# Performance work log

Measured on AMD Instinct MI355X. Metric: run time of the kernel, lower is better.

## Reference

```python
"""Hybrid parallel-head-group backbone block (DEPTH layers) for a flow-matching generator over latent tokens.

Inputs:  x (BATCH, SEQ, D_MODEL) noisy latent tokens on a grid of width GRID_W (row = t // GRID_W, col = t % GRID_W);
         c (BATCH, D_MODEL) conditioning vector; ctx (BATCH, CTX_LEN, D_MODEL) un-noised context prefix tokens;
         c_ctx (D_MODEL,) learned modulation vector used for the context tokens; per-layer weights stacked on a
         leading DEPTH axis.
Output:  latent stream (BATCH, SEQ, D_MODEL) after the final RMSNorm.

Each layer: adaLN-modulated RMSNorm -> one combined input projection whose columns are partitioned among four
parallel head groups (bidirectional gated DeltaNet | windowed GQA with sink | chunked spatial-gating MLP |
bidirectional mLSTM) -> concatenation over head groups -> one output projection -> gated residual; then an
adaLN-modulated squared-ReLU MLP with gated residual. Context and latent tokens share all weights.
"""
import math
import jax
import jax.numpy as jnp
from jax import lax

D_MODEL = 1024
BATCH = 8
SEQ = 2048
DEPTH = 4

CTX_LEN = 256
GRID_W = 64
HEAD_DIM = 64
D_MIX = D_MODEL
GROUP_W = D_MIX // 4
N_GROUP_HEADS = GROUP_W // HEAD_DIM
N_DIR = 2
NORM_EPS = 1e-6
N_MOD = 6
GDN_HEADS = N_GROUP_HEADS
GDN_CONV = 5
GDN_CHUNK = 64
SWA_Q_HEADS = N_GROUP_HEADS
SWA_KV_HEADS = 2
SWA_WINDOW = 128
SWA_BLOCK = 128
ROPE_THETA = 10000.0
GMLP_GROUPS = N_GROUP_HEADS
GMLP_CHUNK = 128
MLSTM_HEADS = N_GROUP_HEADS
MLSTM_CHUNK = 64
D_FF = 4 * D_MODEL

IN_SPLITS = (GROUP_W, GROUP_W, GROUP_W, GROUP_W, N_DIR * GDN_HEADS, N_DIR * GDN_HEADS,
             GROUP_W, SWA_KV_HEADS * HEAD_DIM, SWA_KV_HEADS * HEAD_DIM,
             GROUP_W, GROUP_W,
             GROUP_W, GROUP_W, GROUP_W, GROUP_W, N_DIR * MLSTM_HEADS, N_DIR * MLSTM_HEADS)
D_IN = sum(IN_SPLITS)


def rmsnorm(x, w):
    xf = x.astype(jnp.float32)
    y = xf * lax.rsqrt(jnp.mean(xf * xf, axis=-1, keepdims=True) + NORM_EPS)
    return (y * w.astype(jnp.float32)).astype(x.dtype)


def l2norm(x):
    xf = x.astype(jnp.float32)
    return xf * lax.rsqrt(jnp.sum(xf * xf, axis=-1, keepdims=True) + NORM_EPS)


def heads(t, n):
    return t.reshape(t.shape[:-1] + (n, t.shape[-1] // n))


def split_cols(z):
    out, start = [], 0
    for size in IN_SPLITS:
        out.append(z[..., start:start + size])
        start += size
    return out


def modulate(h, shift, scale):
    return h * (1 + scale) + shift


def dwconv_centred(x, w):
    k, ch = w.shape
    return lax.conv_general_dilated(x, w[:, None, :].astype(x.dtype), window_strides=(1,),
                                    padding=[(k // 2, k // 2)], dimension_numbers=('NWC', 'WIO', 'NWC'),
                                    feature_group_count=ch)


def to_chunks(t, chunk):
    bsz, length, h = t.shape[:3]
    t = t.astype(jnp.float32).reshape((bsz, length // chunk, chunk, h) + t.shape[3:])
    return jnp.moveaxis(t, (1, 3), (0, 2))


def from_chunks(t):
    t = jnp.moveaxis(t, (0, 2), (1, 3))
    return t.reshape((t.shape[0], t.shape[1] * t.shape[2]) + t.shape[3:])


def gdn_scan(q, k, v, g, beta, state):
    '''Chunked gated delta rule. q,k (B,L,H,dk) l2-normalised, v (B,L,H,dv), g log-decay (B,L,H),
    beta (B,L,H), state (B,H,dk,dv): S_t = a_t (I - b_t k_t k_t^T) S_{t-1} + b_t k_t v_t^T, o_t = S_t^T q_t.'''
    dk, dv = q.shape[-1], v.shape[-1]
    q = to_chunks(q, GDN_CHUNK) * dk ** -0.5
    k = to_chunks(k, GDN_CHUNK)
    v = to_chunks(v, GDN_CHUNK)
    g = to_chunks(g, GDN_CHUNK)
    beta = to_chunks(beta, GDN_CHUNK)
    idx = jnp.arange(GDN_CHUNK)
    incl = idx[:, None] >= idx[None, :]
    strict = idx[:, None] > idx[None, :]
    gcum = jnp.cumsum(g, axis=-1)
    decay = jnp.exp(jnp.where(incl, gcum[..., :, None] - gcum[..., None, :], -jnp.inf))
    kbeta = k * beta[..., None]
    a = jnp.where(strict, jnp.einsum('nbhik,nbhjk->nbhij', kbeta, k) * decay, 0.0)
    rhs = jnp.concatenate([v * beta[..., None], kbeta * jnp.exp(gcum)[..., None]], axis=-1)
    sol = lax.linalg.triangular_solve(a + jnp.eye(GDN_CHUNK, dtype=jnp.float32), rhs,
                                      left_side=True, lower=True)
    u, w = sol[..., :dv], sol[..., dv:]
    attn = jnp.einsum('nbhik,nbhjk->nbhij', q, k) * decay
    q_dec = q * jnp.exp(gcum)[..., None]
    k_dec = k * jnp.exp(gcum[..., -1:] - gcum)[..., None]
    g_last = jnp.exp(gcum[..., -1])

    def step(s, inp):
        u_c, w_c, attn_c, q_c, k_c, gl_c = inp
        v_new = u_c - jnp.einsum('bhck,bhkv->bhcv', w_c, s)
        o = jnp.einsum('bhck,bhkv->bhcv', q_c, s) + jnp.einsum('bhij,bhjv->bhiv', attn_c, v_new)
        s = s * gl_c[..., None, None] + jnp.einsum('bhck,bhcv->bhkv', k_c, v_new)
        return s, o

    state, o = lax.scan(step, state, (u, w, attn, q_dec, k_dec, g_last))
    return from_chunks(o), state


def mlstm_scan(q, k, v, ig, fg, state):
    '''Chunkwise-parallel stabilised mLSTM. q,k (B,L,H,dk), v (B,L,H,dv), ig/fg gate pre-activations (B,L,H),
    state = (C (B,H,dk,dv), n (B,H,dk), m (B,H)); h_t = (C_t q_t) / max(|n_t.q_t|, 1) in stabilised units.'''
    dk = q.shape[-1]
    q = to_chunks(q, MLSTM_CHUNK) * dk ** -0.5
    k = to_chunks(k, MLSTM_CHUNK)
    v = to_chunks(v, MLSTM_CHUNK)
    ig = to_chunks(ig, MLSTM_CHUNK)
    logf = jax.nn.log_sigmoid(to_chunks(fg, MLSTM_CHUNK))
    idx = jnp.arange(MLSTM_CHUNK)
    incl = idx[:, None] >= idx[None, :]
    b = jnp.cumsum(logf, axis=-1)
    dmat = jnp.where(incl, b[..., :, None] - b[..., None, :] + ig[..., None, :], -jnp.inf)
    dmax = jnp.max(dmat, axis=-1)
    qk = jnp.einsum('nbhik,nbhjk->nbhij', q, k)
    b_last = b[..., -1]
    w_state = b[..., -1:] - b + ig
    w_state_max = jnp.max(w_state, axis=-1)

    def step(carry, inp):
        c_mem, n_vec, m = carry
        q_c, k_c, v_c, b_c, d_c, dmax_c, qk_c, ws_c, wsmax_c, bl_c = inp
        inter = b_c + m[..., None]
        m_t = jnp.maximum(inter, dmax_c)
        s = qk_c * jnp.exp(d_c - m_t[..., None])
        w_inter = jnp.exp(inter - m_t)
        num = (w_inter[..., None] * jnp.einsum('bhck,bhkv->bhcv', q_c, c_mem)
               + jnp.einsum('bhij,bhjv->bhiv', s, v_c))
        den = w_inter * jnp.einsum('bhck,bhk->bhc', q_c, n_vec) + jnp.sum(s, axis=-1)
        h = num / jnp.maximum(jnp.abs(den), jnp.exp(-m_t))[..., None]
        m_new = jnp.maximum(bl_c + m, wsmax_c)
        carry_decay = jnp.exp(bl_c + m - m_new)
        k_w = k_c * jnp.exp(ws_c - m_new[..., None])[..., None]
        c_mem = carry_decay[..., None, None] * c_mem + jnp.einsum('bhck,bhcv->bhkv', k_w, v_c)
        n_vec = carry_decay[..., None] * n_vec + jnp.sum(k_w, axis=-2)
        return (c_mem, n_vec, m_new), h

    state, h = lax.scan(step, state, (q, k, v, b, dmat, dmax, qk, w_state, w_state_max, b_last))
    return from_chunks(h), state


def bidirectional_prefixed(scan_fn, ctx_seq, ctx_gates, lat_seq, lat_gates, state0):
    '''Per direction: scan the context from state0, then scan the latent tokens from that direction's final
    context state. Gate tensors are (B, L, N_DIR, H); direction d uses slice d. Outputs summed over directions.'''
    out_x, out_c = 0.0, 0.0
    for d in range(N_DIR):
        flip = (lambda t: jnp.flip(t, axis=1)) if d == 1 else (lambda t: t)
        c_args = [flip(t) for t in ctx_seq] + [flip(gt[:, :, d]) for gt in ctx_gates]
        x_args = [flip(t) for t in lat_seq] + [flip(gt[:, :, d]) for gt in lat_gates]
        o_c, ctx_state = scan_fn(*c_args, state0)
        o_x, _ = scan_fn(*x_args, ctx_state)
        out_c = out_c + flip(o_c)
        out_x = out_x + flip(o_x)
    return out_x, out_c


def gdn_mixer(lat, cx, conv_w, a_log, dt_bias, norm_w):
    dtype = lat[0].dtype

    def branch(q, k, v, a, b):
        qkv = jax.nn.silu(dwconv_centred(jnp.concatenate([q, k, v], axis=-1), conv_w))
        q, k, v = jnp.split(qkv, 3, axis=-1)
        g = -jnp.exp(a_log.astype(jnp.float32)) * jax.nn.softplus(
            heads(a.astype(jnp.float32), N_DIR) + dt_bias.astype(jnp.float32))
        beta = jax.nn.sigmoid(heads(b.astype(jnp.float32), N_DIR))
        seq = (l2norm(heads(q, GDN_HEADS)), l2norm(heads(k, GDN_HEADS)), heads(v, GDN_HEADS))
        return seq, (g, beta)

    (sx, gx), (sc, gcx) = branch(*lat[:3], *lat[4:]), branch(*cx[:3], *cx[4:])
    state0 = jnp.zeros((lat[0].shape[0], GDN_HEADS, HEAD_DIM, HEAD_DIM), jnp.float32)
    ox, oc = bidirectional_prefixed(gdn_scan, sc, gcx, sx, gx, state0)

    def finish(o, z):
        o = rmsnorm(o, norm_w) * jax.nn.silu(heads(z.astype(jnp.float32), GDN_HEADS))
        return o.reshape(o.shape[:2] + (GROUP_W,)).astype(dtype)

    return finish(ox, lat[3]), finish(oc, cx[3])


def axial_rope(length, dtype):
    rows = length // GRID_W
    row = jnp.repeat(jnp.arange(rows), GRID_W).astype(jnp.float32)
    col = (jnp.arange(rows * GRID_W) % GRID_W).astype(jnp.float32)
    n_freq = HEAD_DIM // 4
    inv = jnp.power(ROPE_THETA, -jnp.arange(n_freq, dtype=jnp.float32) / n_freq)
    ang = jnp.concatenate([row[:, None] * inv, col[:, None] * inv], axis=-1)
    return jnp.cos(ang)[:, None, :].astype(dtype), jnp.sin(ang)[:, None, :].astype(dtype)


def apply_rope(t, cos, sin):
    half = t.shape[-1] // 2
    t1, t2 = t[..., :half], t[..., half:]
    return jnp.concatenate([t1 * cos - t2 * sin, t1 * sin + t2 * cos], axis=-1)


def sink_softmax(sink_logit, scores):
    sk = jnp.broadcast_to(sink_logit, scores.shape[:-1] + (1,))
    return jax.nn.softmax(jnp.concatenate([sk, scores], axis=-1), axis=-1)[..., 1:]


def banded_window_attention(q, k, v, kc, vc, sink):
    bsz, length, hq, dh = q.shape
    hkv = k.shape[2]
    grp = hq // hkv
    blk = SWA_BLOCK
    nb = length // blk
    scale = dh ** -0.5
    qb = q.reshape(bsz, nb, blk, hkv, grp, dh)

    def band(t):
        tp = jnp.pad(t, ((0, 0), (blk, blk), (0, 0), (0, 0))).reshape(bsz, nb + 2, blk, hkv, dh)
        return jnp.concatenate([tp[:, :-2], tp[:, 1:-1], tp[:, 2:]], axis=2)

    kb, vb = band(k), band(v)
    s_loc = jnp.einsum('bnqhgd,bnkhd->bnhgqk', qb, kb).astype(jnp.float32) * scale
    s_ctx = jnp.einsum('bnqhgd,bchd->bnhgqc', qb, kc).astype(jnp.float32) * scale
    qi = jnp.arange(blk)[:, None]
    kj = jnp.arange(3 * blk)[None, :]
    kpos = jnp.arange(nb)[:, None, None] * blk + kj[None] - blk
    mask = (jnp.abs(kj - blk - qi) <= SWA_WINDOW)[None] & (kpos >= 0) & (kpos < length)
    s_loc = jnp.where(mask[None, :, None, None], s_loc, -jnp.inf)
    sk = sink.astype(jnp.float32).reshape(hkv, grp)[None, None, :, :, None, None]
    p = sink_softmax(sk, jnp.concatenate([s_loc, s_ctx], axis=-1)).astype(v.dtype)
    p_loc, p_ctx = p[..., :3 * blk], p[..., 3 * blk:]
    o = (jnp.einsum('bnhgqk,bnkhd->bnqhgd', p_loc, vb)
         + jnp.einsum('bnhgqc,bchd->bnqhgd', p_ctx, vc))
    return o.reshape(bsz, length, hq * dh)


def context_attention(qc, kc, vc, sink):
    bsz, lc, hq, dh = qc.shape
    hkv = kc.shape[2]
    grp = hq // hkv
    q = qc.reshape(bsz, lc, hkv, grp, dh)
    s = jnp.einsum('bqhgd,bkhd->bhgqk', q, kc).astype(jnp.float32) * dh ** -0.5
    sk = sink.astype(jnp.float32).reshape(hkv, grp)[None, :, :, None, None]
    p = sink_softmax(sk, s).astype(vc.dtype)
    return jnp.einsum('bhgqk,bkhd->bqhgd', p, vc).reshape(bsz, lc, hq * dh)


def swa_mixer(lat, cx, sink):
    qx, kx, vx = lat
    qc, kc, vc = cx
    cos, sin = axial_rope(qx.shape[1], qx.dtype)
    qx = apply_rope(heads(qx, SWA_Q_HEADS), cos, sin)
    kx = apply_rope(heads(kx, SWA_KV_HEADS), cos, sin)
    kc, vc = heads(kc, SWA_KV_HEADS), heads(vc, SWA_KV_HEADS)
    o_x = banded_window_attention(qx, kx, heads(vx, SWA_KV_HEADS), kc, vc, sink)
    o_c = context_attention(heads(qc, SWA_Q_HEADS), kc, vc, sink)
    return o_x, o_c


def gmlp_mixer(u, v, w_s, b_s, norm_w):
    bsz, length, _ = u.shape
    n = length // GMLP_CHUNK
    u = jax.nn.gelu(u)
    v = rmsnorm(jax.nn.gelu(v), norm_w)
    vb = v.reshape(bsz, n, GMLP_CHUNK, GMLP_GROUPS, GROUP_W // GMLP_GROUPS)
    mixed = jnp.einsum('gpq,bnqgd->bnpgd', w_s, vb) + b_s.T[None, None, :, :, None]
    return u * mixed.reshape(bsz, length, GROUP_W)


def mlstm_mixer(lat, cx, ig_bias, fg_bias, norm_w):
    dtype = lat[0].dtype

    def branch(q, k, v, i, f):
        seq = (heads(q, MLSTM_HEADS), heads(k, MLSTM_HEADS), heads(v, MLSTM_HEADS))
        gates = (heads(i.astype(jnp.float32), N_DIR) + ig_bias.astype(jnp.float32),
                 heads(f.astype(jnp.float32), N_DIR) + fg_bias.astype(jnp.float32))
        return seq, gates

    (sx, gx), (sc, gcx) = branch(*lat[:3], *lat[4:]), branch(*cx[:3], *cx[4:])
    bsz = lat[0].shape[0]
    state0 = (jnp.zeros((bsz, MLSTM_HEADS, HEAD_DIM, HEAD_DIM), jnp.float32),
              jnp.zeros((bsz, MLSTM_HEADS, HEAD_DIM), jnp.float32),
              jnp.zeros((bsz, MLSTM_HEADS), jnp.float32))
    hx, hc = bidirectional_prefixed(mlstm_scan, sc, gcx, sx, gx, state0)

    def finish(h, o):
        h = rmsnorm(h, norm_w.reshape(MLSTM_HEADS, HEAD_DIM)).reshape(h.shape[:2] + (GROUP_W,))
        return (jax.nn.sigmoid(o.astype(jnp.float32)) * h).astype(dtype)

    return finish(hx, lat[3]), finish(hc, cx[3])


def token_mixing(hx, hc, w_in, gdn_conv_w, gdn_a_log, gdn_dt_bias, gdn_norm_w, swa_sink,
                 gmlp_w_s, gmlp_b_s, gmlp_norm_w, mlstm_ig_bias, mlstm_fg_bias, mlstm_norm_w):
    zx = split_cols(hx @ w_in)
    zc = split_cols(hc @ w_in)
    a_x, a_c = gdn_mixer(zx[0:6], zc[0:6], gdn_conv_w, gdn_a_log, gdn_dt_bias, gdn_norm_w)
    b_x, b_c = swa_mixer(zx[6:9], zc[6:9], swa_sink)
    c_x = gmlp_mixer(zx[9], zx[10], gmlp_w_s, gmlp_b_s, gmlp_norm_w)
    c_c = gmlp_mixer(zc[9], zc[10], gmlp_w_s, gmlp_b_s, gmlp_norm_w)
    d_x, d_c = mlstm_mixer(zx[11:17], zc[11:17], mlstm_ig_bias, mlstm_fg_bias, mlstm_norm_w)
    mix_x = jnp.concatenate([a_x, b_x, c_x, d_x], axis=-1)
    mix_c = jnp.concatenate([a_c, b_c, c_c, d_c], axis=-1)
    return mix_x, mix_c


def channel_mlp(h, w1, w2):
    return jnp.square(jax.nn.relu(h @ w1)) @ w2


def setup_inputs(seed: int = 0) -> dict:
    key = jax.random.key(seed)
    ks = iter(jax.random.split(key, 32))
    f32 = jnp.float32

    def nrm(shape, s):
        return jax.random.normal(next(ks), shape, f32) * s

    x = nrm((BATCH, SEQ, D_MODEL), 1.0)
    c = nrm((BATCH, D_MODEL), 1.0)
    ctx = nrm((BATCH, CTX_LEN, D_MODEL), 1.0)
    c_ctx = nrm((D_MODEL,), 1.0)
    ada_w = nrm((DEPTH, D_MODEL, N_MOD * D_MODEL), 0.5 * D_MODEL ** -0.5)
    ada_b = nrm((DEPTH, N_MOD * D_MODEL), 0.02)
    norm1_w = 1.0 + nrm((DEPTH, D_MODEL), 0.02)
    norm2_w = 1.0 + nrm((DEPTH, D_MODEL), 0.02)
    w_in = nrm((DEPTH, D_MODEL, D_IN), D_MODEL ** -0.5)
    w_out = nrm((DEPTH, D_MIX, D_MODEL), D_MIX ** -0.5)
    gdn_conv_w = nrm((DEPTH, GDN_CONV, 3 * GROUP_W), GDN_CONV ** -0.5)
    gdn_a_log = jnp.log(jax.random.uniform(next(ks), (DEPTH, N_DIR, GDN_HEADS), f32, 1.0, 16.0))
    dt = jnp.exp(jax.random.uniform(next(ks), (DEPTH, N_DIR, GDN_HEADS), f32,
                                    math.log(1e-3), math.log(1e-1)))
    gdn_dt_bias = dt + jnp.log(-jnp.expm1(-dt))
    gdn_norm_w = 1.0 + nrm((DEPTH, HEAD_DIM), 0.02)
    swa_sink = nrm((DEPTH, SWA_Q_HEADS), 1.0)
    gmlp_w_s = nrm((DEPTH, GMLP_GROUPS, GMLP_CHUNK, GMLP_CHUNK), GMLP_CHUNK ** -0.5)
    gmlp_b_s = 1.0 + nrm((DEPTH, GMLP_GROUPS, GMLP_CHUNK), 0.02)
    gmlp_norm_w = 1.0 + nrm((DEPTH, GROUP_W), 0.02)
    mlstm_ig_bias = nrm((DEPTH, N_DIR, MLSTM_HEADS), 0.1)
    mlstm_fg_bias = 3.0 + 3.0 * jax.random.uniform(next(ks), (DEPTH, N_DIR, MLSTM_HEADS), f32)
    mlstm_norm_w = 1.0 + nrm((DEPTH, GROUP_W), 0.02)
    mlp_w1 = nrm((DEPTH, D_MODEL, D_FF), D_MODEL ** -0.5)
    mlp_w2 = nrm((DEPTH, D_FF, D_MODEL), D_FF ** -0.5)
    final_norm_w = 1.0 + nrm((D_MODEL,), 0.02)
    return {'x': x, 'c': c, 'ctx': ctx, 'c_ctx': c_ctx, 'ada_w': ada_w, 'ada_b': ada_b,
            'norm1_w': norm1_w, 'norm2_w': norm2_w, 'w_in': w_in, 'w_out': w_out,
            'gdn_conv_w': gdn_conv_w, 'gdn_a_log': gdn_a_log, 'gdn_dt_bias': gdn_dt_bias,
            'gdn_norm_w': gdn_norm_w, 'swa_sink': swa_sink, 'gmlp_w_s': gmlp_w_s, 'gmlp_b_s': gmlp_b_s,
            'gmlp_norm_w': gmlp_norm_w, 'mlstm_ig_bias': mlstm_ig_bias, 'mlstm_fg_bias': mlstm_fg_bias,
            'mlstm_norm_w': mlstm_norm_w, 'mlp_w1': mlp_w1, 'mlp_w2': mlp_w2, 'final_norm_w': final_norm_w}


def reference(x, c, ctx, c_ctx, ada_w, ada_b, norm1_w, norm2_w, w_in, w_out, gdn_conv_w, gdn_a_log,
              gdn_dt_bias, gdn_norm_w, swa_sink, gmlp_w_s, gmlp_b_s, gmlp_norm_w, mlstm_ig_bias,
              mlstm_fg_bias, mlstm_norm_w, mlp_w1, mlp_w2, final_norm_w):
    for l in range(DEPTH):
        last = l == DEPTH - 1
        mod_x = jnp.split((jax.nn.silu(c) @ ada_w[l] + ada_b[l])[:, None, :], N_MOD, axis=-1)
        mod_c = jnp.split((jax.nn.silu(c_ctx) @ ada_w[l] + ada_b[l])[None, None, :], N_MOD, axis=-1)
        hx = modulate(rmsnorm(x, norm1_w[l]), mod_x[0], mod_x[1])
        hc = modulate(rmsnorm(ctx, norm1_w[l]), mod_c[0], mod_c[1])
        mix_x, mix_c = token_mixing(hx, hc, w_in[l], gdn_conv_w[l], gdn_a_log[l], gdn_dt_bias[l],
                                    gdn_norm_w[l], swa_sink[l], gmlp_w_s[l], gmlp_b_s[l], gmlp_norm_w[l],
                                    mlstm_ig_bias[l], mlstm_fg_bias[l], mlstm_norm_w[l])
        x = x + mod_x[2] * (mix_x @ w_out[l])
        x = x + mod_x[5] * channel_mlp(modulate(rmsnorm(x, norm2_w[l]), mod_x[3], mod_x[4]),
                                       mlp_w1[l], mlp_w2[l])
        if not last:
            ctx = ctx + mod_c[2] * (mix_c @ w_out[l])
            ctx = ctx + mod_c[5] * channel_mlp(modulate(rmsnorm(ctx, norm2_w[l]), mod_c[3], mod_c[4]),
                                               mlp_w1[l], mlp_w2[l])
    return rmsnorm(x, final_norm_w)
```

## Files before the change

kernel.hip:

```cpp
#include <hip/hip_runtime.h>
#include <cstdio>
#include <cstdint>
#ifndef MK_PER_PHASE
#define MK_PER_PHASE 0
#endif
#define PROBE_KIND -1
#define PROBE_SUB 0
namespace pg8 {
#define PG8_LAS __attribute__((address_space(3)))
typedef unsigned short bf16_t;
typedef short bf16x8 __attribute__((ext_vector_type(8)));
typedef float f32x4 __attribute__((ext_vector_type(4)));
typedef unsigned u32x4 __attribute__((ext_vector_type(4)));
constexpr int BM = 256, BK = 64, HALF = 128, HTB = HALF * BK * 2  , STAGE_BYTES = 8 * HTB, NXCD = 8, WGM = 8;

__host__ __device__ __forceinline__ int lds_byte(int r, int c) { const int st = (r >> 4) * 2 + (c >> 5), rr = r & 15, cc = c & 31, ob = rr * 64 + cc * 2; return st * 1024 + (ob ^ (((ob >> 9) & 1) << 5)); }
__host__ __device__ __forceinline__ void stage_rc(int b, int& R, int& C) { const int st = b / 1024, sb = b % 1024, swz = sb ^ (((sb >> 9) & 1) << 5); R = (st >> 1) * 16 + swz / 64; C = (st & 1) * 32 + (swz % 64) / 2; }
__host__ __device__ __forceinline__ int perm32(int rho) { const int n = rho >> 4, i = rho & 15; return 8 * (i >> 2) + 4 * n + (i & 3); }

struct Unit { int pm, pn, kofs, nt, slab; };
struct Gemm { const bf16_t* A; const bf16_t* Bt; int M, N, K, lda, ldb; };

struct StaticOrder {
    int nM, nN, nwg, G, c, ntk, nsp, nsplit, kslice, pm0;
    __host__ __device__ void init(int M, int N, int K, int G_, int c_) { nM = M / BM; nN = N / BM; nwg = nM * nN; G = G_; c = c_; ntk = K / BK; nsp = 0; nsplit = 1; kslice = K; pm0 = nM; }
    __host__ __device__ void add_split(int npanels, int nsplit_, int K) { nsplit = nsplit_; kslice = K / nsplit_; nsp = npanels * nN * nsplit_; }
    __host__ __device__ void map(long L, Unit& u) const {
        int wgid = (int)L; { const int q = nwg / NXCD, r = nwg % NXCD, xcd = wgid % NXCD, off = wgid / NXCD; wgid = (xcd < r ? xcd * (q + 1) : r * (q + 1) + (xcd - r) * q) + off; }
        const int nig = WGM * nN, gid = wgid / nig, fm = gid * WGM, gsz = (nM - fm) < WGM ? (nM - fm) : WGM;
        u.pm = fm + ((wgid % nig) % gsz); u.pn = (wgid % nig) / gsz; u.kofs = 0; u.nt = ntk; u.slab = 0;
    }
    __host__ __device__ bool next(int i, Unit& u) const {
        const long L = (long)i * G + c;
        if (L < nwg) { map(L, u); return true; }
        const long J = L - nwg; if (J >= nsp) return false;
        const int ks = (int)(J % nsplit), tile = (int)(J / nsplit);
        u.pn = tile % nN; u.pm = pm0 + tile / nN; u.kofs = ks * kslice; u.nt = kslice / BK; u.slab = ks + 1; return true;
    }
    __device__ __forceinline__ void a_ready(const Unit&) const {}
    __device__ __forceinline__ void done(const Unit&) const {}
};

__device__ __forceinline__ unsigned cvt_pk_bf16(float lo, float hi) { unsigned r; asm volatile("v_cvt_pk_bf16_f32 %0, %1, %2" : "=v"(r) : "v"(lo), "v"(hi)); return r; }

template <int ACT  > struct EpiBf16 {
    static constexpr bool PERM = true, AFTER_DRAIN = false;
    bf16_t* O; int ldc;
    __device__ __forceinline__ void operator()(const f32x4 (&acc)[2][2][4][2], const Unit& u, int wr, int wc, int fr, int fq) const {
        const int row0 = u.pm * BM + wr * 64 + fr; const int col0 = u.pn * BM + wc * 32 + 8 * fq;
#pragma unroll
        for (int ai = 0; ai < 2; ++ai)
#pragma unroll
            for (int m = 0; m < 4; ++m) { bf16_t* rowp = O + (size_t)(row0 + ai * HALF + m * 16) * ldc + col0;
#pragma unroll
                for (int bj = 0; bj < 2; ++bj) { f32x4 v0 = acc[ai][bj][m][0], v1 = acc[ai][bj][m][1];
                    if (ACT == 1) {
#pragma unroll
                        for (int e = 0; e < 4; ++e) { float a = fmaxf(v0[e], 0.f), b = fmaxf(v1[e], 0.f); v0[e] = a * a; v1[e] = b * b; } }
                    u32x4 w; w.x = cvt_pk_bf16(v0[0], v0[1]); w.y = cvt_pk_bf16(v0[2], v0[3]); w.z = cvt_pk_bf16(v1[0], v1[1]); w.w = cvt_pk_bf16(v1[2], v1[3]);
                    *(u32x4*)(rowp + bj * HALF) = w; } }
    }
};

struct EpiResid {
    static constexpr bool PERM = false, AFTER_DRAIN = false;
    float* xlat; float* xctx; const float* gmod; float* slab;
    __device__ __forceinline__ void operator()(const f32x4 (&acc)[2][2][4][2], const Unit& u, int wr, int wc, int fr, int fq) const {
        if (u.slab) {
            float* sb = slab + (size_t)(u.slab - 1) * 2048 * 1024 + (size_t)(u.pm - 64) * BM * 1024 + u.pn * BM + wc * 32 + 4 * fq;
#pragma unroll
            for (int ai = 0; ai < 2; ++ai)
#pragma unroll
                for (int m = 0; m < 4; ++m) { float* rowp = sb + (size_t)(ai * HALF + wr * 64 + m * 16 + fr) * 1024;
#pragma unroll
                    for (int bj = 0; bj < 2; ++bj)
#pragma unroll
                        for (int n = 0; n < 2; ++n) *(f32x4*)(rowp + bj * HALF + n * 16) = acc[ai][bj][m][n]; }
            return;
        }
        const int bm = u.pm < 64 ? (u.pm >> 3) : 8;
        float* base = u.pm < 64 ? xlat + (size_t)u.pm * BM * 1024 : xctx + (size_t)(u.pm - 64) * BM * 1024;
        const float* g = gmod + bm * 6144;
        const int col0 = u.pn * BM + wc * 32 + 4 * fq;
        f32x4 gv[2][2];
#pragma unroll
        for (int bj = 0; bj < 2; ++bj)
#pragma unroll
            for (int n = 0; n < 2; ++n) gv[bj][n] = *(const f32x4*)(g + col0 + bj * HALF + n * 16);
#pragma unroll
        for (int ai = 0; ai < 2; ++ai)
#pragma unroll
            for (int m = 0; m < 4; ++m) { float* rowp = base + (size_t)(ai * HALF + wr * 64 + m * 16 + fr) * 1024 + col0;
                f32x4 xv[2][2];
#pragma unroll
                for (int bj = 0; bj < 2; ++bj)
#pragma unroll
                    for (int n = 0; n < 2; ++n) xv[bj][n] = *(const f32x4*)(rowp + bj * HALF + n * 16);
#pragma unroll
                for (int bj = 0; bj < 2; ++bj)
#pragma unroll
                    for (int n = 0; n < 2; ++n) *(f32x4*)(rowp + bj * HALF + n * 16) = xv[bj][n] + gv[bj][n] * acc[ai][bj][m][n];
                if (m & 1) asm volatile("" ::: "memory"); }
    }
};

template <class Epi, class Sched, bool ALIGN_EPI = false, bool SP2 = false, bool UNIFORM_NT = false>
__device__ __forceinline__ void gemm_phase(PG8_LAS unsigned char* lds, const Gemm g, const Sched& S, const Epi& E, int tid_in) {
    int tid_o = tid_in; asm volatile("" : "+v"(tid_o)); const int tid = tid_o, wid = __builtin_amdgcn_readfirstlane(tid >> 6), lane = tid & 63, wr = wid >> 2, wc = wid & 3, fr = lane & 15, fq = lane >> 4;
    const int lda = g.lda, ldb = g.ldb; const int nt_uniform = g.K / BK;
    unsigned voffA[2], voffB[2];
#pragma unroll
    for (int i = 0; i < 2; ++i) { int R, C; stage_rc(tid * 16 + i * 8192, R, C); const int Rb = Epi::PERM ? ((R & ~31) + perm32(R & 31)) : R;
        voffA[i] = (unsigned)(R * lda + C) * 2u; voffB[i] = (unsigned)(Rb * ldb + C) * 2u; }
    const size_t kstep = (size_t)(BK * 2);
    const size_t hstepA = (size_t)HALF * lda * 2, hstepB = (size_t)HALF * ldb * 2;
    const size_t tstepA = 2 * hstepA, tstepB = 2 * hstepB;
    const unsigned ldsw = (unsigned)wid * 1024u;
    const int aoff = lds_byte(wr * 64 + fr, fq * 8), boff = lds_byte(wc * 32 + fr, fq * 8);
#define PG8_SA(b, h) (((b) * 2 + (h)) * HTB)
#define PG8_SB(b, h) ((4 + (b) * 2 + (h)) * HTB)
#define PG8_STAGE(bufoff, gbase, voff) do { _Pragma("unroll") for (int _i = 0; _i < 2; ++_i) \
        __builtin_amdgcn_global_load_lds((const unsigned*)((const char*)(gbase) + (voff)[_i]), (PG8_LAS unsigned*)(lds + (bufoff) + ldsw + _i * 8192), 16, 0, 0); } while (0)
#define PG8_LDA(dst, b, h) do { _Pragma("unroll") for (int m = 0; m < 4; ++m) _Pragma("unroll") for (int k = 0; k < 2; ++k) dst[m][k] = *(const PG8_LAS bf16x8*)(lds + PG8_SA(b, h) + aoff + m * 2048 + k * 1024); } while (0)
#define PG8_LDB(dst, b, h) do { _Pragma("unroll") for (int n = 0; n < 2; ++n) _Pragma("unroll") for (int k = 0; k < 2; ++k) dst[n][k] = *(const PG8_LAS bf16x8*)(lds + PG8_SB(b, h) + boff + n * 2048 + k * 1024); } while (0)
#define PG8_MMA(ai, bj, At, Bt) do { __builtin_amdgcn_s_setprio(1); _Pragma("unroll") for (int m = 0; m < 4; ++m) _Pragma("unroll") for (int n = 0; n < 2; ++n) _Pragma("unroll") for (int k = 0; k < 2; ++k) \
        acc[ai][bj][m][n] = __builtin_amdgcn_mfma_f32_16x16x32_bf16(Bt[n][k], At[m][k], acc[ai][bj][m][n], 0, 0, 0); __builtin_amdgcn_s_setprio(0); } while (0)
#define PG8_WAIT_V(n) asm volatile("s_waitcnt vmcnt(" #n ")" ::: "memory")
#define PG8_WAIT_L(n) asm volatile("s_waitcnt lgkmcnt(" #n ")" ::: "memory")
#define PG8_BAR __builtin_amdgcn_s_barrier()
#define PG8_SCHED __builtin_amdgcn_sched_barrier(0)
    Unit cur, nxt; int ui = 0;
    if (!S.next(0, cur)) return;
    f32x4 acc[2][2][4][2];
#pragma unroll
    for (int a = 0; a < 2; ++a)
#pragma unroll
        for (int b = 0; b < 2; ++b)
#pragma unroll
            for (int m = 0; m < 4; ++m)
#pragma unroll
                for (int n = 0; n < 2; ++n) acc[a][b][m][n] = (f32x4){0.f, 0.f, 0.f, 0.f};
    bf16x8 At[4][2], B0[2][2], B1[2][2];
    const char* cA = (const char*)g.A + (size_t)cur.pm * tstepA + (size_t)cur.kofs * 2; const char* cB = (const char*)g.Bt + (size_t)cur.pn * tstepB + (size_t)cur.kofs * 2;
    S.a_ready(cur);
    if constexpr (SP2) {
        PG8_STAGE(PG8_SB(0, 0), cB, voffB); PG8_STAGE(PG8_SB(0, 1), cB + hstepB, voffB); PG8_STAGE(PG8_SA(0, 0), cA, voffA); PG8_STAGE(PG8_SA(0, 1), cA + hstepA, voffA);
        if (wr == 1) PG8_BAR;
        PG8_WAIT_V(2); PG8_BAR;
        PG8_STAGE(PG8_SB(1, 0), cB + kstep, voffB); PG8_STAGE(PG8_SA(1, 0), cA + kstep, voffA); PG8_STAGE(PG8_SB(1, 1), cB + hstepB + kstep, voffB);
        PG8_WAIT_V(6); PG8_BAR;
    } else {
        PG8_STAGE(PG8_SB(0, 0), cB, voffB); PG8_STAGE(PG8_SA(0, 0), cA, voffA); PG8_STAGE(PG8_SB(0, 1), cB + hstepB, voffB); PG8_STAGE(PG8_SA(0, 1), cA + hstepA, voffA);
        if (wr == 1) PG8_BAR;
        PG8_WAIT_V(4); PG8_BAR;
        PG8_STAGE(PG8_SB(1, 0), cB + kstep, voffB); PG8_STAGE(PG8_SA(1, 0), cA + kstep, voffA); PG8_STAGE(PG8_SB(1, 1), cB + hstepB + kstep, voffB);
        PG8_WAIT_V(6); PG8_BAR;
    }
    for (;;) {
        const bool has_next = S.next(ui + 1, nxt);
        const char* nA = has_next ? (const char*)g.A + (size_t)nxt.pm * tstepA + (size_t)nxt.kofs * 2 : cA; const char* nB = has_next ? (const char*)g.Bt + (size_t)nxt.pn * tstepB + (size_t)nxt.kofs * 2 : cB;
        const int nt = UNIFORM_NT ? nt_uniform : cur.nt;
        for (int t = 0; t < nt; t += 2) {
            const bool last = (t == nt - 2);
            const char* a1 = cA + (size_t)(t + 1) * kstep;
            const char* a2 = last ? nA : cA + (size_t)(t + 2) * kstep; const char* b2 = last ? nB : cB + (size_t)(t + 2) * kstep;
            const char* a3 = a2 + kstep; const char* b3 = b2 + kstep;
            if (last && has_next) S.a_ready(nxt);
            if constexpr (SP2) {
            PG8_LDB(B0, 0, 0); PG8_LDB(B1, 0, 1); PG8_SCHED; PG8_LDA(At, 0, 0); PG8_STAGE(PG8_SA(1, 1), a1 + hstepA, voffA);
            PG8_WAIT_V(8); PG8_WAIT_L(0); PG8_BAR; PG8_MMA(0, 0, At, B0); PG8_MMA(0, 1, At, B1); PG8_BAR; PG8_SCHED;
            PG8_LDA(At, 0, 1); PG8_STAGE(PG8_SB(0, 0), b2, voffB); PG8_STAGE(PG8_SB(0, 1), b2 + hstepB, voffB); PG8_STAGE(PG8_SA(0, 0), a2, voffA);
            PG8_WAIT_V(8); PG8_WAIT_L(0); PG8_BAR; PG8_MMA(1, 0, At, B0); PG8_MMA(1, 1, At, B1); PG8_BAR; PG8_SCHED;
            PG8_LDB(B0, 1, 0); PG8_LDB(B1, 1, 1); PG8_SCHED; PG8_LDA(At, 1, 0); PG8_STAGE(PG8_SA(0, 1), a2 + hstepA, voffA);
            PG8_WAIT_V(8); PG8_WAIT_L(0); PG8_BAR; PG8_MMA(0, 0, At, B0); PG8_MMA(0, 1, At, B1); PG8_BAR; PG8_SCHED;
            PG8_LDA(At, 1, 1); PG8_STAGE(PG8_SB(1, 0), b3, voffB); PG8_STAGE(PG8_SB(1, 1), b3 + hstepB, voffB); PG8_STAGE(PG8_SA(1, 0), a3, voffA);
            PG8_WAIT_V(8); PG8_WAIT_L(0); PG8_BAR; PG8_MMA(1, 0, At, B0); PG8_MMA(1, 1, At, B1); PG8_BAR; PG8_SCHED;
            } else {
            PG8_LDB(B0, 0, 0); PG8_SCHED; PG8_LDA(At, 0, 0); PG8_STAGE(PG8_SA(1, 1), a1 + hstepA, voffA);
            PG8_WAIT_L(8); PG8_BAR; PG8_WAIT_L(0); PG8_MMA(0, 0, At, B0); PG8_BAR; PG8_SCHED;
            PG8_LDB(B1, 0, 1); PG8_STAGE(PG8_SB(0, 0), b2, voffB);
            PG8_BAR; PG8_WAIT_L(0); PG8_MMA(0, 1, At, B1); PG8_BAR;
            PG8_LDA(At, 0, 1); PG8_STAGE(PG8_SA(0, 0), a2, voffA);
            PG8_BAR; PG8_WAIT_L(0); PG8_MMA(1, 0, At, B0); PG8_BAR; PG8_SCHED;
            PG8_STAGE(PG8_SB(0, 1), b2 + hstepB, voffB);
            PG8_WAIT_V(6); PG8_BAR; PG8_MMA(1, 1, At, B1); PG8_BAR;
            PG8_LDB(B0, 1, 0); PG8_SCHED; PG8_LDA(At, 1, 0); PG8_STAGE(PG8_SA(0, 1), a2 + hstepA, voffA);
            PG8_WAIT_L(8); PG8_BAR; PG8_WAIT_L(0); PG8_MMA(0, 0, At, B0); PG8_BAR; PG8_SCHED;
            PG8_LDB(B1, 1, 1); PG8_STAGE(PG8_SB(1, 0), b3, voffB);
            PG8_BAR; PG8_WAIT_L(0); PG8_MMA(0, 1, At, B1); PG8_BAR;
            PG8_LDA(At, 1, 1); PG8_STAGE(PG8_SA(1, 0), a3, voffA);
            PG8_BAR; PG8_WAIT_L(0); PG8_MMA(1, 0, At, B0); PG8_BAR; PG8_SCHED;
            PG8_STAGE(PG8_SB(1, 1), b3 + hstepB, voffB);
            PG8_WAIT_V(6); PG8_BAR; PG8_MMA(1, 1, At, B1); PG8_BAR;
            }
        }
        if constexpr (ALIGN_EPI) { if (wr == 0) PG8_BAR; }
        if constexpr (!Epi::AFTER_DRAIN) { E(acc, cur, wr, wc, fr, fq); S.done(cur); }
        if (!has_next) break;
#pragma unroll
        for (int a = 0; a < 2; ++a)
#pragma unroll
            for (int b = 0; b < 2; ++b)
#pragma unroll
                for (int m = 0; m < 4; ++m)
#pragma unroll
                    for (int n = 0; n < 2; ++n) acc[a][b][m][n] = (f32x4){0.f, 0.f, 0.f, 0.f};
        cur = nxt; cA = nA; cB = nB; ++ui;
        if constexpr (ALIGN_EPI) { if (wr == 1) PG8_BAR; }
    }
    PG8_WAIT_V(0);
    if constexpr (!ALIGN_EPI) { if (wr == 0) PG8_BAR; }
    PG8_BAR;
    if constexpr (Epi::AFTER_DRAIN) { E.fused(acc, cur, wr, wc, fr, fq, lds, wid, lane); S.done(cur); }
#undef PG8_SA
#undef PG8_SB
#undef PG8_STAGE
#undef PG8_LDA
#undef PG8_LDB
#undef PG8_MMA
#undef PG8_WAIT_V
#undef PG8_WAIT_L
#undef PG8_BAR
#undef PG8_SCHED
}
}
constexpr int NWAVES = 8;
constexpr int NB = 8, SEQ = 2048, CTXL = 256, D = 1024, DEPTH = 4, FF = 4096;
constexpr int MLAT = NB * SEQ, MCTX = NB * CTXL, MALL = MLAT + MCTX;
constexpr int ZW = 3328;
constexpr int ZC_GQ = 0, ZC_GK = 256, ZC_GV = 512, ZC_GZ = 768, ZC_SQ = 1024, ZC_SK = 1280, ZC_SV = 1408, ZC_MU = 1536, ZC_MV = 1792,
              ZC_LQ = 2048, ZC_LK = 2304, ZC_LV = 2560, ZC_LO = 2816, ZC_GA = 3072, ZC_GB = 3080, ZC_LI = 3088, ZC_LF = 3096;
constexpr float EPS = 1e-6f;
constexpr size_t MiB = 1u << 20;
constexpr size_t WS_CTL = 0, CTL_ZERO_BYTES = 65536;
constexpr size_t WS_MOD = 1 * MiB;
constexpr size_t WS_WIN = 2 * MiB, WS_WOUT = 9 * MiB, WS_W1 = 11 * MiB, WS_W2 = 19 * MiB, WS_WSP = 27 * MiB;
constexpr size_t WS_CHS = 27 * MiB + 512 * 1024;
constexpr size_t WS_GLG = 27 * MiB + 768 * 1024;
constexpr size_t WS_XC = 29 * MiB;
constexpr size_t WS_H = 37 * MiB;
constexpr size_t WS_MIX = 73 * MiB;
constexpr size_t WS_Z = 109 * MiB;
constexpr size_t WS_PG = 226 * MiB;
constexpr size_t WS_PM = 298 * MiB;
constexpr size_t WS_HID = 109 * MiB;
constexpr size_t WS_SLAB = 254 * MiB;
constexpr size_t WS_WSET2 = 343 * MiB;
constexpr size_t WSET_STRIDE = WS_WSET2 - 2 * MiB;
constexpr size_t WS_END = 369 * MiB;
constexpr int NSPLIT_OUT = 2, NSPLIT_2 = 4;
constexpr int CW_BAR = 1024;
constexpr int LDS_BYTES = 147456;
constexpr int MISC_OFF = 131072 + 8192;

#define LAS __attribute__((address_space(3)))
typedef unsigned short bf16_t;
typedef unsigned v4u __attribute__((ext_vector_type(4)));
typedef unsigned v2u __attribute__((ext_vector_type(2)));
typedef float f32x4 __attribute__((ext_vector_type(4)));
typedef short bf16x8 __attribute__((ext_vector_type(8)));
#define LDS_WAIT() asm volatile("s_waitcnt lgkmcnt(0)" ::: "memory")
#define VM_WAIT() asm volatile("s_waitcnt vmcnt(0)" ::: "memory")
typedef float f32x2_ __attribute__((ext_vector_type(2)));
typedef __bf16 bf16x2_ __attribute__((ext_vector_type(2)));
__device__ __forceinline__ unsigned pk2(float lo, float hi) { const f32x2_ v = {lo, hi}; const bf16x2_ r = __builtin_convertvector(v, bf16x2_); return __builtin_bit_cast(unsigned, r); }
__device__ __forceinline__ unsigned f2bf(float f) { return pk2(f, 0.f) & 0xffffu; }
__device__ __forceinline__ float bf2f(unsigned v) { return __builtin_bit_cast(float, v << 16); }
__device__ __forceinline__ float bflo(unsigned w) { return __builtin_bit_cast(float, w << 16); }
__device__ __forceinline__ float bfhi(unsigned w) { return __builtin_bit_cast(float, w & 0xffff0000u); }
template <int CTRL> __device__ __forceinline__ float dppf(float x) { return __builtin_bit_cast(float, __builtin_amdgcn_update_dpp(0, __builtin_bit_cast(int, x), CTRL, 0xF, 0xF, true)); }
__device__ __forceinline__ float row16_sum(float v) { v += dppf<0xB1>(v); v += dppf<0x4E>(v); v += dppf<0x141>(v); v += dppf<0x140>(v); return v; }
__device__ __forceinline__ float row16_max(float v) { v = fmaxf(v, dppf<0xB1>(v)); v = fmaxf(v, dppf<0x4E>(v)); v = fmaxf(v, dppf<0x141>(v)); v = fmaxf(v, dppf<0x140>(v)); return v; }
__device__ __forceinline__ float quad_sum(float v) { v += dppf<0xB1>(v); v += dppf<0x4E>(v); return v; }
template <int N> __device__ __forceinline__ float row16_bcast(float v) { return dppf<0x150 + N>(v); }
__device__ __forceinline__ float wave_sum(float v) { v = row16_sum(v); v += __shfl_xor(v, 16); v += __shfl_xor(v, 32); return v; }
__device__ __forceinline__ float frcp(float x) { return __builtin_amdgcn_rcpf(x); }
__device__ __forceinline__ float frsq(float x) { return __builtin_amdgcn_rsqf(x); }
__device__ __forceinline__ float fexp(float x) { return __builtin_amdgcn_exp2f(x * 1.4426950408889634f); }
__device__ __forceinline__ float flog1p(float y) { return y < 0.02f ? y * (1.0f - y * (0.5f - y * (0.33333333f - 0.25f * y))) : __builtin_amdgcn_logf(1.0f + y) * 0.6931471805599453f; }
__device__ __forceinline__ float sigmoidf_(float x) { return frcp(1.f + fexp(-x)); }
__device__ __forceinline__ float siluf_(float x) { return x * frcp(1.f + fexp(-x)); }
__device__ __forceinline__ float softplusf_(float x) { return x > 20.f ? x : flog1p(fexp(x)); }
__device__ __forceinline__ float logsigf_(float x) { return x >= 0.f ? -flog1p(fexp(-x)) : x - flog1p(fexp(x)); }
__device__ __forceinline__ float geluf_(float x) { const float u = 0.7978845608028654f * (x + 0.044715f * x * x * x); const float th = 1.0f - 2.0f * frcp(1.0f + fexp(2.0f * u)); return 0.5f * x * (1.f + th); }
template <int KS> __device__ __forceinline__ f32x4 mma_ll(const LAS bf16_t* A, int lda, const LAS bf16_t* Bt, int ldb, f32x4 acc, int lane) {
    const LAS bf16_t* ap = A + (lane & 15) * lda + 8 * (lane >> 4);
    const LAS bf16_t* bp = Bt + (lane & 15) * ldb + 8 * (lane >> 4);
#pragma unroll
    for (int ks = 0; ks < KS; ++ks) {
        const bf16x8 a = *(const LAS bf16x8*)(ap + 32 * ks); const bf16x8 b = *(const LAS bf16x8*)(bp + 32 * ks);
        acc = __builtin_amdgcn_mfma_f32_16x16x32_bf16(a, b, acc, 0, 0, 0);
    }
    return acc;
}
__device__ __forceinline__ v2u pack4(const f32x4 v) { v2u r; r.x = pk2(v[0], v[1]); r.y = pk2(v[2], v[3]); return r; }
__device__ __forceinline__ f32x4 unpack4(const v2u w) { f32x4 r; r[0] = bflo(w.x); r[1] = bfhi(w.x); r[2] = bflo(w.y); r[3] = bfhi(w.y); return r; }
__device__ __forceinline__ int chunk_row0(int b, int cidx) { return cidx < 4 ? MLAT + b * CTXL + cidx * 64 : b * SEQ + (cidx - 4) * 64; }

#define XB_TMO      128
#define XB_XCNT(j)  (256  + 64 * (j))
#define XB_XSUB(j)  (1280 + 64 * (j))
#define XB_XGEN(j)  (2304 + 64 * (j))
#define XB_TOP      3328
#define XB_TOPGEN   3392
#define XCD_BAR_WORDS 3456
#define XB_SPIN_CAP (1u << 18)

__device__ __forceinline__ unsigned xb_ld(unsigned* p)              { return __hip_atomic_load(p, __ATOMIC_RELAXED, __HIP_MEMORY_SCOPE_AGENT); }
__device__ __forceinline__ unsigned xb_add(unsigned* p, unsigned v) { return __hip_atomic_fetch_add(p, v, __ATOMIC_RELAXED, __HIP_MEMORY_SCOPE_AGENT); }
__device__ __forceinline__ unsigned xb_xcc_id() { return (unsigned)__builtin_amdgcn_s_getreg((3 << 11) | 20) & 0xFu; }
#define XB_SPIN(cond, bar) do { unsigned _sp = 0; while (cond) { __builtin_amdgcn_s_sleep(1); \
    if ((++_sp & 255u) == 0u) { if (xb_ld(&(bar)[XB_TMO])) break; if (_sp > XB_SPIN_CAP) { atomicAdd(&(bar)[XB_TMO], 1u); break; } } } } while (0)

struct XcdBarrier {
    unsigned* bar; unsigned x;
    volatile LAS unsigned* st;
};

__device__ __forceinline__ XcdBarrier xcd_barrier_post(unsigned* bar, volatile LAS unsigned* st, int tid) {
    XcdBarrier b; b.bar = bar; b.x = xb_xcc_id(); b.st = st;
    if (tid == 0) (void)xb_add(&bar[XB_XCNT(b.x)], 1u);
    return b;
}
__device__ __forceinline__ void xcd_barrier_complete(unsigned* bar, unsigned x, unsigned& nloc, unsigned& nx) {
    const unsigned G = gridDim.x * gridDim.y * gridDim.z;
    unsigned sum, cnt, mine, sp = 0u;
    for (;;) {
        sum = 0u; cnt = 0u; mine = 0u;
#pragma unroll
        for (unsigned j = 0; j < 16; ++j) { const unsigned c = xb_ld(&bar[XB_XCNT(j)]); sum += c; cnt += (c > 0u) ? 1u : 0u; mine = (j == x) ? c : mine; }
        if (sum == G) break;
        __builtin_amdgcn_s_sleep(1);
        if ((++sp & 255u) == 0u) { if (xb_ld(&bar[XB_TMO])) break; if (sp > XB_SPIN_CAP) { atomicAdd(&bar[XB_TMO], 1u); break; } }
    }
    nloc = mine > 0u ? mine : 1u; nx = cnt > 0u ? cnt : 1u;
}

__device__ __forceinline__ void xcd_barrier(const XcdBarrier& b, int tid) {
    asm volatile("s_waitcnt vmcnt(0)" ::: "memory");
    __syncthreads();
    if (tid == 0) {
        unsigned* bar = b.bar;
        __builtin_amdgcn_s_waitcnt(0);
        unsigned nloc = b.st[0], nx = b.st[1];
        if (nloc == 0u) { xcd_barrier_complete(bar, b.x, nloc, nx); b.st[0] = nloc; b.st[1] = nx; }
        const unsigned old = xb_add(&bar[XB_XSUB(b.x)], 1u);
        const unsigned gen = old / nloc;
        if (old + 1u == (gen + 1u) * nloc) {
            __builtin_amdgcn_fence(__ATOMIC_RELEASE, "agent");
            asm volatile("s_waitcnt vmcnt(0)" ::: "memory");
            const unsigned og = xb_add(&bar[XB_TOP], 1u);
            const unsigned tg = og / nx;
            if (og + 1u == (tg + 1u) * nx) xb_add(&bar[XB_TOPGEN], 1u);
            else XB_SPIN(xb_ld(&bar[XB_TOPGEN]) == tg, bar);
            __builtin_amdgcn_fence(__ATOMIC_ACQUIRE, "agent");
            xb_add(&bar[XB_XGEN(b.x)], 1u);
            asm volatile("s_waitcnt vmcnt(0)" ::: "memory");
        } else {
            XB_SPIN(xb_ld(&bar[XB_XGEN(b.x)]) == gen, bar);
            __builtin_amdgcn_fence(__ATOMIC_ACQUIRE, "agent");
            asm volatile("s_waitcnt vmcnt(0)" ::: "memory");
        }
    }
    __syncthreads();
}

struct Frame {
    LAS unsigned char* lds;
    int wave, G, gw, NGW;
    const float *x, *c, *ctx, *cctx, *ada_w, *ada_b, *norm1_w, *norm2_w, *w_in, *w_out, *conv_w, *a_log, *dt_bias, *gdn_norm_w, *sink, *w_s, *b_s,
                *gmlp_norm_w, *ig_bias, *fg_bias, *mlstm_norm_w, *w1, *w2, *final_w;
    float* out; unsigned char* ws;
    float *MOD, *XC, *CHS, *GLG, *GLM, *WI, *PEND, *SLAB;
    bf16_t *WIN, *WOUT, *W1, *W2, *WSP, *H, *MIX, *Z, *PG, *PM, *HID;
};

__device__ __forceinline__ int fresh_lane() { int t; asm volatile("v_mbcnt_lo_u32_b32 %0, -1, 0\n\tv_mbcnt_hi_u32_b32 %0, -1, %0" : "=v"(t)); return t; }
__device__ __forceinline__ void phase_mod(const Frame& F) {
    LAS float* sact = (LAS float*)F.lds;
    LAS float* part = sact + 9 * 1024;
    const int lane0 = fresh_lane(), tid0 = F.wave * 64 + lane0;
    for (int i = tid0; i < 9 * 1024; i += NWAVES * 64) { const float v = i < 8192 ? F.c[i] : F.cctx[i - 8192]; sact[i] = v * frcp(1.f + fexp(-v)); }
    __syncthreads();
    for (int task = blockIdx.x; task < DEPTH * 48; task += F.G) {
        const int lane = fresh_lane(), tid = F.wave * 64 + lane;
        const int l = task / 48, cg = task % 48, col = cg * 128 + 2 * lane, k0 = F.wave * 128;
        const float* w = F.ada_w + (size_t)l * 1024 * 6144 + (size_t)k0 * 6144 + col;
        float a0[9], a1[9];
#pragma unroll
        for (int b = 0; b < 9; ++b) { a0[b] = 0.f; a1[b] = 0.f; }
#pragma unroll 8
        for (int k = 0; k < 128; ++k) { const f32x2_ wv = *(const f32x2_*)(w + (size_t)k * 6144);
#pragma unroll
            for (int b = 0; b < 9; ++b) { const float sv = sact[b * 1024 + k0 + k]; a0[b] += sv * wv[0]; a1[b] += sv * wv[1]; } }
#pragma unroll
        for (int b = 0; b < 9; ++b) { part[(F.wave * 9 + b) * 128 + 2 * lane] = a0[b]; part[(F.wave * 9 + b) * 128 + 2 * lane + 1] = a1[b]; }
        __syncthreads();
        for (int o = tid; o < 9 * 128; o += NWAVES * 64) { const int b = o >> 7, cc = o & 127; float s = F.ada_b[l * 6144 + cg * 128 + cc];
#pragma unroll
            for (int wv = 0; wv < 8; ++wv) s += part[(wv * 9 + b) * 128 + cc];
            F.MOD[(l * 9 + b) * 6144 + cg * 128 + cc] = s; }
        __syncthreads();
    }
}

__device__ __forceinline__ void transpose_item(const float* W, int K, int N, int Ndst, bf16_t* WT, LAS float* scr, int item, int lane, bool remap) {
    const int nblk = Ndst / 32, kb = item / nblk, nb = item % nblk, k0 = 64 * kb, n0 = 32 * nb;
    const int n = n0 + (lane & 31);
    const int src = remap ? (n < 1024 ? n : n < 3072 ? n + 16 : n < 3088 ? n - 2048 : n < 3104 ? n : -1) : n;
    float wv[32]; const int srcc = src >= 0 ? src : 0;
#pragma unroll
    for (int i = 0; i < 32; ++i) wv[i] = W[(size_t)(k0 + 2 * i + (lane >> 5)) * N + srcc];
#pragma unroll
    for (int i = 0; i < 32; ++i) scr[(2 * i + (lane >> 5)) * 33 + (lane & 31)] = src >= 0 ? wv[i] : 0.f;
    LDS_WAIT(); asm volatile("" ::: "memory");
    const int c = lane & 7;
#pragma unroll
    for (int j = 0; j < 4; ++j) { const int nn = (lane >> 3) + 8 * j; const LAS float* s = scr + (8 * c) * 33 + nn;
        v4u o; o.x = pk2(s[0 * 33], s[1 * 33]); o.y = pk2(s[2 * 33], s[3 * 33]); o.z = pk2(s[4 * 33], s[5 * 33]); o.w = pk2(s[6 * 33], s[7 * 33]);
        *(v4u*)(WT + (size_t)(n0 + nn) * K + k0 + 8 * c) = o; }
    LDS_WAIT(); asm volatile("" ::: "memory");
}
__device__ __forceinline__ void convert_weights(const Frame& F, int l, int gw, int ngw) {
    LAS float* scr = (LAS float*)(F.lds + F.wave * 16384);
    unsigned char* wb = F.ws + (size_t)(l & 1) * WSET_STRIDE;
    bf16_t* dWIN = (bf16_t*)(wb + WS_WIN); bf16_t* dWOUT = (bf16_t*)(wb + WS_WOUT); bf16_t* dW1 = (bf16_t*)(wb + WS_W1); bf16_t* dW2 = (bf16_t*)(wb + WS_W2); bf16_t* dWSP = (bf16_t*)(wb + WS_WSP);
    constexpr int I_IN = 16 * (ZW / 32), I_OUT = 16 * 32, I_1 = 16 * 128, I_2 = 64 * 32, I_S = 128;
    for (int it = gw; it < I_IN + I_OUT + I_1 + I_2 + I_S; it += ngw) {
        int r = it; const int lane = fresh_lane();
        if (r < I_IN) { transpose_item(F.w_in + (size_t)l * 1024 * 3104, 1024, 3104, ZW, dWIN, scr, r, lane, true); continue; } r -= I_IN;
        if (r < I_OUT) { transpose_item(F.w_out + (size_t)l * 1024 * 1024, 1024, 1024, 1024, dWOUT, scr, r, lane, false); continue; } r -= I_OUT;
        if (r < I_1) { transpose_item(F.w1 + (size_t)l * 1024 * 4096, 1024, 4096, 4096, dW1, scr, r, lane, false); continue; } r -= I_1;
        if (r < I_2) { transpose_item(F.w2 + (size_t)l * 4096 * 1024, 4096, 1024, 1024, dW2, scr, r, lane, false); continue; } r -= I_2;
        { const float* s = F.w_s + (size_t)l * 65536 + r * 512 + lane * 8; const f32x4 a = *(const f32x4*)s, b = *(const f32x4*)(s + 4);
          v4u o; o.x = pk2(a[0], a[1]); o.y = pk2(a[2], a[3]); o.z = pk2(b[0], b[1]); o.w = pk2(b[2], b[3]); *(v4u*)(dWSP + r * 512 + lane * 8) = o; }
    }
}

__device__ __forceinline__ void phase_norm(const Frame& F, int l, int which, int nrows, int nslab, const float* sgate) {
    const float* nwp = (which == 0 ? F.norm1_w : F.norm2_w) + l * 1024;
    const bool init = (which == 0 && l == 0);
    const int lane = fresh_lane();
    f32x4 nwv[4];
#pragma unroll
    for (int j = 0; j < 4; ++j) nwv[j] = *(const f32x4*)(nwp + 256 * j + 4 * lane);
    int m = F.gw; if (m >= nrows) return;
    f32x4 v[4], vn[4];
    { const bool lat = m < MLAT; const float* src = init ? (lat ? F.x + (size_t)m * 1024 : F.ctx + (size_t)(m - MLAT) * 1024) : (lat ? F.out + (size_t)m * 1024 : F.XC + (size_t)(m - MLAT) * 1024);
#pragma unroll
      for (int j = 0; j < 4; ++j) v[j] = *(const f32x4*)(src + 256 * j + 4 * lane); }
    for (; m < nrows; m += F.NGW) {
        const bool lat = m < MLAT; const int bm = lat ? (m >> 11) : 8;
        float* xrow = lat ? F.out + (size_t)m * 1024 : F.XC + (size_t)(m - MLAT) * 1024;
        const float* mod = F.MOD + (l * 9 + bm) * 6144 + (which == 0 ? 0 : 3 * 1024);
        f32x4 shv[4], scv[4];
#pragma unroll
        for (int j = 0; j < 4; ++j) { const int col = 256 * j + 4 * lane; shv[j] = *(const f32x4*)(mod + col); scv[j] = *(const f32x4*)(mod + 1024 + col); }
        const int mn = m + F.NGW;
        if (mn < nrows) { const bool latn = mn < MLAT; const float* srcn = init ? (latn ? F.x + (size_t)mn * 1024 : F.ctx + (size_t)(mn - MLAT) * 1024) : (latn ? F.out + (size_t)mn * 1024 : F.XC + (size_t)(mn - MLAT) * 1024);
#pragma unroll
            for (int j = 0; j < 4; ++j) vn[j] = *(const f32x4*)(srcn + 256 * j + 4 * lane); }
        const bool red = !lat && nslab > 0;
        if (red) {
#pragma unroll
            for (int j = 0; j < 4; ++j) { f32x4 a = {0.f, 0.f, 0.f, 0.f};
                for (int k = 0; k < nslab; ++k) a += *(const f32x4*)(F.SLAB + ((size_t)k * MCTX + (m - MLAT)) * 1024 + 256 * j + 4 * lane);
                v[j] += a * *(const f32x4*)(sgate + 256 * j + 4 * lane); }
        }
        float s = 0.f;
#pragma unroll
        for (int j = 0; j < 4; ++j) s += (v[j][0] * v[j][0] + v[j][1] * v[j][1]) + (v[j][2] * v[j][2] + v[j][3] * v[j][3]);
        const float rstd = frsq(wave_sum(s) * (1.f / 1024.f) + EPS);
#pragma unroll
        for (int j = 0; j < 4; ++j) {
            const int col = 256 * j + 4 * lane;
            if (init || red) *(f32x4*)(xrow + col) = v[j];
            const f32x4 hh = (v[j] * rstd * nwv[j]) * (scv[j] + 1.0f) + shv[j];
            *(v2u*)(F.H + (size_t)m * 1024 + col) = pack4(hh);
        }
#pragma unroll
        for (int j = 0; j < 4; ++j) v[j] = vn[j];
    }
}
__device__ __forceinline__ void phase_final(const Frame& F, bool poison) {
    for (int m = F.gw; m < MLAT; m += F.NGW) {
        const int lane = fresh_lane();
        float* xrow = F.out + (size_t)m * 1024;
        f32x4 v[4]; float s = 0.f;
#pragma unroll
        for (int j = 0; j < 4; ++j) { v[j] = *(const f32x4*)(xrow + 256 * j + 4 * lane); s += (v[j][0] * v[j][0] + v[j][1] * v[j][1]) + (v[j][2] * v[j][2] + v[j][3] * v[j][3]); }
        float rstd = frsq(wave_sum(s) * (1.f / 1024.f) + EPS);
        if (poison) rstd = __builtin_nanf("");
        f32x4 nwv[4];
#pragma unroll
        for (int j = 0; j < 4; ++j) nwv[j] = *(const f32x4*)(F.final_w + 256 * j + 4 * lane);
#pragma unroll
        for (int j = 0; j < 4; ++j) *(f32x4*)(xrow + 256 * j + 4 * lane) = v[j] * rstd * nwv[j];
    }
}

__device__ __forceinline__ void ew_unit(const Frame& F, int l, int rg) {
    const int r0 = rg * 16;
    const int t_o = F.wave * 64 + fresh_lane();
    const int tid = t_o, lane_ = t_o & 63, wave_ = __builtin_amdgcn_readfirstlane(t_o >> 6);
    unsigned short ra[6], rb[6];
#pragma unroll
    for (int j = 0; j < 6; ++j) { const int idx = tid + 512 * j, rr = idx / 192, pr = idx % 192, hd = pr >> 5, f = pr & 31;
        const bf16_t* p = F.Z + (size_t)(r0 + rr) * ZW + (hd < 4 ? ZC_SQ + hd * 64 : ZC_SK + (hd - 4) * 64) + f; ra[j] = p[0]; rb[j] = p[32]; }
#pragma unroll
    for (int j = 0; j < 6; ++j) {
        const int idx = tid + 512 * j, rr = idx / 192, pr = idx % 192, hd = pr >> 5, f = pr & 31, row = r0 + rr;
        bf16_t* p = F.Z + (size_t)row * ZW + (hd < 4 ? ZC_SQ + hd * 64 : ZC_SK + (hd - 4) * 64) + f;
        const float t1 = bf2f(ra[j]), t2 = bf2f(rb[j]);
        if (row < MLAT) {
            const int t = row & (SEQ - 1); const float pos = (float)(f < 16 ? (t >> 6) : (t & 63));
            const float inv = __builtin_amdgcn_exp2f(-(float)(f & 15) * 0.8304820237218406f);
            const float rev = pos * inv * 0.15915494309189535f; const float cs = __builtin_amdgcn_cosf(rev), sn = __builtin_amdgcn_sinf(rev);
            const float sc = hd < 4 ? 0.125f : 1.0f;
            p[0] = (bf16_t)f2bf((t1 * cs - t2 * sn) * sc); p[32] = (bf16_t)f2bf((t1 * sn + t2 * cs) * sc);
        } else if (hd < 4) {
            p[0] = (bf16_t)f2bf(t1 * 0.125f); p[32] = (bf16_t)f2bf(t2 * 0.125f);
        }
    }
    v2u ur[2], vr[2];
#pragma unroll
    for (int j = 0; j < 2; ++j) { const bf16_t* zr = F.Z + (size_t)(r0 + 2 * wave_ + j) * ZW + 4 * lane_; ur[j] = *(const v2u*)(zr + ZC_MU); vr[j] = *(const v2u*)(zr + ZC_MV); }
    const f32x4 gnw = *(const f32x4*)(F.gmlp_norm_w + l * 256 + 4 * lane_);
#pragma unroll
    for (int j = 0; j < 2; ++j) {
        bf16_t* zr = F.Z + (size_t)(r0 + 2 * wave_ + j) * ZW + 4 * lane_;
        f32x4 u = unpack4(ur[j]), v = unpack4(vr[j]); float ss = 0.f;
#pragma unroll
        for (int e = 0; e < 4; ++e) { u[e] = geluf_(u[e]); v[e] = geluf_(v[e]); ss += v[e] * v[e]; }
        const float rs = frsq(wave_sum(ss) * (1.f / 256.f) + EPS);
        *(v2u*)(zr + ZC_MU) = pack4(u); *(v2u*)(zr + ZC_MV) = pack4(v * rs * gnw);
    }
}
__device__ __forceinline__ void chs_unit(const Frame& F, int l, int ck) {
    const int b = ck / 36, cidx = ck % 36, row0 = chunk_row0(b, cidx);
    const int t = F.wave * 64 + fresh_lane();
    LAS float* G = (LAS float*)F.lds;
#pragma unroll
    for (int j = 0; j < 2; ++j) { const int idx = t + 512 * j, p = idx >> 4, c = idx & 15, dh = c & 7;
        const float raw = bf2f(F.Z[(size_t)(row0 + p) * ZW + ZC_LI + c]);
        G[c * 64 + p] = c < 8 ? raw + F.ig_bias[l * 8 + dh] : logsigf_(raw + F.fg_bias[l * 8 + dh]); }
    __syncthreads();
    if (t < 8) { const int d = t >> 2, h = t & 3; float bsum = 0.f, mx = -1e30f;
        for (int i = 0; i < 64; ++i) { const int p = d ? 63 - i : i; bsum += G[(8 + t) * 64 + p]; mx = fmaxf(mx, G[t * 64 + p] - bsum); }
        float* o = F.CHS + ((((b * 4 + h) * 2 + d) * 36) + cidx) * 2; o[0] = bsum; o[1] = bsum + mx; }
    __syncthreads();
}

__device__ __forceinline__ void gdn_prep_unit(const Frame& F, int l, int u, int stop = 99, bf16_t* PGo = nullptr) {
    if (!PGo) PGo = F.PG;
    const int b = u / 144, h = (u / 36) & 3, cidx = u % 36;
    const int row0 = chunk_row0(b, cidx);
    const int seg_lo = cidx < 4 ? MLAT + b * CTXL : b * SEQ, seg_hi = seg_lo + (cidx < 4 ? CTXL : SEQ);
    const int t_o = F.wave * 64 + fresh_lane();
    const int t = t_o, lane = t & 63, w = __builtin_amdgcn_readfirstlane(t >> 6), lr = lane & 15, lq = lane >> 4;
    LAS unsigned char* L = F.lds;
    LAS bf16_t* Qs = (LAS bf16_t*)(L + 0); LAS bf16_t* Ks = (LAS bf16_t*)(L + 9216); LAS bf16_t* Kt = (LAS bf16_t*)(L + 18432); LAS bf16_t* Vt = (LAS bf16_t*)(L + 27648);
    LAS float* gS = (LAS float*)(L + 36864); LAS float* bS = gS + 128; LAS float* gcS = gS + 256; LAS float* totS = gS + 384;
    LAS float* As = (LAS float*)(L + 38912);
    LAS float* CV = (LAS float*)(L + 38912);
    LAS bf16_t* UT = (LAS bf16_t*)(L + 38912); LAS bf16_t* UTd = UT + 4608; LAS bf16_t* WT = UT + 9216; LAS bf16_t* WTd = UT + 13824;
    LAS bf16_t* Tb = (LAS bf16_t*)(L + 75776);
    LAS bf16_t* At = (LAS bf16_t*)(L + 112640);
    if (t < 384) {
        const int pair = t % 96, rg = t / 96, c0 = 2 * pair, part = c0 >> 6, d0 = c0 & 63, zcol = part * 256 + h * 64 + d0;
        float cw[5][2];
#pragma unroll
        for (int j = 0; j < 5; ++j) { const float* wp = F.conv_w + (size_t)(l * 5 + j) * 768 + part * 256 + h * 64 + d0; cw[j][0] = wp[0]; cw[j][1] = wp[1]; }
        float win[20][2];
        unsigned raw[20];
        { const int rbase = row0 + rg * 16 - 2; const bf16_t* zc = F.Z + zcol;
#pragma unroll
          for (int rr = 0; rr < 20; ++rr) { int row = rbase + rr; row = row < seg_lo ? seg_lo : (row >= seg_hi ? seg_hi - 1 : row); raw[rr] = *(const unsigned*)(zc + (size_t)row * ZW); }
          asm volatile("" : "+v"(raw[0]), "+v"(raw[1]), "+v"(raw[2]), "+v"(raw[3]), "+v"(raw[4]), "+v"(raw[5]), "+v"(raw[6]), "+v"(raw[7]), "+v"(raw[8]), "+v"(raw[9]));
          asm volatile("" : "+v"(raw[10]), "+v"(raw[11]), "+v"(raw[12]), "+v"(raw[13]), "+v"(raw[14]), "+v"(raw[15]), "+v"(raw[16]), "+v"(raw[17]), "+v"(raw[18]), "+v"(raw[19]));
#pragma unroll
          for (int rr = 0; rr < 20; ++rr) { const int row = rbase + rr; const unsigned wv = (row >= seg_lo && row < seg_hi) ? raw[rr] : 0u; win[rr][0] = bflo(wv); win[rr][1] = bfhi(wv); } }
#pragma unroll
        for (int i = 0; i < 16; ++i) { float a0 = 0.f, a1 = 0.f;
#pragma unroll
            for (int j = 0; j < 5; ++j) { a0 += cw[j][0] * win[i + j][0]; a1 += cw[j][1] * win[i + j][1]; }
            CV[(rg * 16 + i) * 196 + c0] = siluf_(a0); CV[(rg * 16 + i) * 196 + c0 + 1] = siluf_(a1); }
    } else {
        const int tt = t - 384, d = tt >> 6, p = tt & 63; const bf16_t* zr = F.Z + (size_t)(row0 + p) * ZW;
        const float a = bf2f(zr[ZC_GA + d * 4 + h]), bb = bf2f(zr[ZC_GB + d * 4 + h]);
        gS[d * 64 + p] = -fexp(F.a_log[l * 8 + d * 4 + h]) * softplusf_(a + F.dt_bias[l * 8 + d * 4 + h]);
        bS[d * 64 + p] = sigmoidf_(bb);
    }
    __syncthreads();
    if (stop <= 1) return;
    {
        const int combo = t >> 2, sub = t & 3, row = combo & 63, part = combo >> 6;
        float v[16]; float ss = 0.f;
#pragma unroll
        for (int i = 0; i < 16; ++i) { v[i] = CV[row * 196 + part * 64 + sub * 16 + i]; ss += v[i] * v[i]; }
        ss = quad_sum(ss);
        const float rs = frsq(ss + EPS);
        LAS bf16_t* dst = (part == 0 ? Qs : Ks) + row * 72 + sub * 16;
        v4u o0, o1;
        o0.x = pk2(v[0] * rs, v[1] * rs); o0.y = pk2(v[2] * rs, v[3] * rs); o0.z = pk2(v[4] * rs, v[5] * rs); o0.w = pk2(v[6] * rs, v[7] * rs);
        o1.x = pk2(v[8] * rs, v[9] * rs); o1.y = pk2(v[10] * rs, v[11] * rs); o1.z = pk2(v[12] * rs, v[13] * rs); o1.w = pk2(v[14] * rs, v[15] * rs);
        *(LAS v4u*)dst = o0; *(LAS v4u*)(dst + 8) = o1;
        if (part == 1) {
#pragma unroll
            for (int i = 0; i < 16; ++i) Kt[(sub * 16 + i) * 72 + row] = (bf16_t)f2bf(v[i] * rs);
        }
        const int vrow = t & 63, dg = t >> 6;
#pragma unroll
        for (int i = 0; i < 8; ++i) Vt[(dg * 8 + i) * 72 + vrow] = (bf16_t)f2bf(CV[vrow * 196 + 128 + dg * 8 + i]);
        if (w < 2) { const int d = w, p = d ? 63 - lane : lane; float s = gS[d * 64 + p];
#pragma unroll
            for (int off = 1; off < 64; off <<= 1) { const float y = __shfl_up(s, off); if (lane >= off) s += y; }
            gcS[d * 64 + p] = s; if (lane == 63) totS[d] = s; }
    }
    __syncthreads();
    if (stop <= 2) return;
#pragma unroll
    for (int k2 = 0; k2 < 2; ++k2) {
        const int tt = 2 * w + k2, mt = tt >> 2, nt = tt & 3;
        f32x4 accG = {0.f, 0.f, 0.f, 0.f}, accQ = {0.f, 0.f, 0.f, 0.f};
        accG = mma_ll<2>(Ks + mt * 16 * 72, 72, Ks + nt * 16 * 72, 72, accG, lane);
        accQ = mma_ll<2>(Ks + mt * 16 * 72, 72, Qs + nt * 16 * 72, 72, accQ, lane);
        const int n = nt * 16 + lr, m0 = mt * 16 + 4 * lq;
#pragma unroll
        for (int d = 0; d < 2; ++d) {
            const float gcn = gcS[d * 64 + n], bn = bS[d * 64 + n];
            f32x4 av, tv;
#pragma unroll
            for (int i = 0; i < 4; ++i) { const int m = m0 + i; const float gcm = gcS[d * 64 + m];
                const bool strict = d == 0 ? (m < n) : (m > n); const bool incl = d == 0 ? (m <= n) : (m >= n);
                const float e = fexp(incl ? (gcn - gcm) : 0.f);
                av[i] = strict ? bn * accG[i] * e : 0.f; tv[i] = incl ? 0.125f * accQ[i] * e : 0.f; }
#pragma unroll
            for (int i = 0; i < 4; ++i) { const int si = d ? 63 - n : n, sj = d ? 63 - (m0 + i) : m0 + i; As[d * 4352 + (si >> 1) * 136 + sj * 2 + (si & 1)] = av[i]; }
            *(LAS v2u*)(At + d * 4608 + n * 72 + m0) = pack4(tv);
        }
    }
    __syncthreads();
    if (stop <= 3) return;
    if (w < 2) {
        const int d = w; const LAS float* Ad = As + d * 4352;
        float tr[64]; int lane_o = lane;
#pragma unroll
        for (int ip = 0; ip < 32; ++ip) {
            const int i0 = 2 * ip;
            f32x4 rv[32];
#pragma unroll
            for (int jp = 0; jp <= ip; ++jp) rv[jp] = *(const LAS f32x4*)(Ad + ip * 136 + 4 * jp);
            asm volatile("" : "+v"(lane_o) :: "memory");
            f32x2_ a0 = {0.f, 0.f}, a1 = {0.f, 0.f}, a2 = {0.f, 0.f}, a3 = {0.f, 0.f};
#pragma unroll
            for (int jp = 0; jp < ip; ++jp) {
                const f32x2_ ta = {tr[2 * jp], tr[2 * jp]}, tb = {tr[2 * jp + 1], tr[2 * jp + 1]};
                const f32x2_ va = {rv[jp][0], rv[jp][1]}, vb = {rv[jp][2], rv[jp][3]};
                if (jp & 1) { a2 += va * ta; a3 += vb * tb; } else { a0 += va * ta; a1 += vb * tb; }
            }
            const f32x2_ sum = (a0 + a1) + (a2 + a3);
            const float t0 = (lane_o == i0 ? 1.f : 0.f) - sum[0];
            tr[i0] = t0;
            tr[i0 + 1] = (lane_o == i0 + 1 ? 1.f : 0.f) - sum[1] - rv[ip][1] * t0;
        }
        const int pb = d ? 63 - lane : lane; const float sb = bS[d * 64 + pb], sbe = sb * fexp(gcS[d * 64 + pb]);
        LAS bf16_t* T0 = Tb + d * 9216; LAS bf16_t* T1 = T0 + 4608;
#pragma unroll
        for (int i = 0; i < 64; ++i) { const int pa = d ? 63 - i : i; T0[pa * 72 + pb] = (bf16_t)f2bf(tr[i] * sb); T1[pa * 72 + pb] = (bf16_t)f2bf(tr[i] * sbe); }
    }
    __syncthreads();
    if (stop <= 4) return;
#pragma unroll 1
    for (int d = 0; d < 2; ++d) {
        const int ud = u * 2 + d; const float tot = totS[d];
        const LAS bf16_t* T0 = Tb + d * 9216; const LAS bf16_t* T1 = T0 + 4608; const LAS bf16_t* Ad = At + d * 4608;
        {
            const bool isw = w >= 4; const LAS bf16_t* Aop = isw ? T1 : T0; const LAS bf16_t* Bop = isw ? Kt : Vt;
            LAS bf16_t* o0 = isw ? WT : UT; LAS bf16_t* o1 = isw ? WTd : UTd;
#pragma unroll
            for (int k4 = 0; k4 < 4; ++k4) { const int tt = (w & 3) * 4 + k4, mt = tt >> 2, nt = tt & 3;
                f32x4 acc = {0.f, 0.f, 0.f, 0.f}; acc = mma_ll<2>(Aop + mt * 16 * 72, 72, Bop + nt * 16 * 72, 72, acc, lane);
                const int n = nt * 16 + lr, m0 = mt * 16 + 4 * lq; f32x4 dv;
#pragma unroll
                for (int i = 0; i < 4; ++i) dv[i] = acc[i] * fexp(tot - gcS[d * 64 + m0 + i]);
                *(LAS v2u*)(o0 + n * 72 + m0) = pack4(acc); *(LAS v2u*)(o1 + n * 72 + m0) = pack4(dv); }
        }
        __syncthreads();
        {
            const int prod = w >> 1; bf16_t* gout = PGo + (size_t)ud * 16384 + prod * 4096;
            const LAS bf16_t* Aop = prod == 0 ? WTd : prod == 1 ? Kt : prod == 2 ? WT : Ad;
            const LAS bf16_t* Bop = prod == 0 ? Kt : prod == 1 ? UTd : prod == 2 ? Ad : UT;
#pragma unroll
            for (int k8 = 0; k8 < 8; ++k8) { const int tt = (w & 1) * 8 + k8, mt = tt >> 2, nt = tt & 3;
                f32x4 acc = {0.f, 0.f, 0.f, 0.f}; acc = mma_ll<2>(Aop + mt * 16 * 72, 72, Bop + nt * 16 * 72, 72, acc, lane);
                const int n = nt * 16 + lr, m0 = mt * 16 + 4 * lq;
                if (prod == 2) { const f32x4 qv = unpack4(*(const LAS v2u*)(Qs + n * 72 + m0)); const float e = 0.125f * fexp(gcS[d * 64 + n]); acc = qv * e - acc; }
                const int off = (prod == 0 || prod == 2) ? ((nt * 2 + (mt >> 1)) * 64 + ((mt & 1) * 2 + (lq >> 1)) * 16 + lr) * 8 + 4 * (lq & 1) : ((mt * 4 + nt) * 64 + lane) * 4;
                *(v2u*)(gout + off) = pack4(acc); }
        }
        if (t == 0 && PGo == F.PG) F.GLG[ud] = fexp(tot);
        __syncthreads();
    }
}

__device__ __forceinline__ void mlstm_prep_unit(const Frame& F, int l, int u) {
    const int b = u / 144, h = (u / 36) & 3, cidx = u % 36;
    const int row0 = chunk_row0(b, cidx);
    const int t_o = F.wave * 64 + fresh_lane();
    const int t = t_o, lane = t & 63, w = __builtin_amdgcn_readfirstlane(t >> 6), lr = lane & 15, lq = lane >> 4;
    LAS unsigned char* L = F.lds;
    LAS bf16_t* Qs = (LAS bf16_t*)(L + 0); LAS bf16_t* Ks = (LAS bf16_t*)(L + 9216); LAS bf16_t* Vta = (LAS bf16_t*)(L + 18432);
    LAS bf16_t* Kte = (LAS bf16_t*)(L + 29952);
    LAS bf16_t* S0 = (LAS bf16_t*)(L + 48384);
    LAS float* igS = (LAS float*)(L + 66816); LAS float* lfS = igS + 128; LAS float* bS = igS + 256; LAS float* dmS = igS + 384; LAS float* rS = igS + 512;
    LAS float* flS = igS + 640; LAS float* eS = igS + 768; LAS float* mpS = igS + 896; LAS float* chS = igS + 904;
    {
        const int r = t >> 3, seg = t & 7; const bf16_t* zr = F.Z + (size_t)(row0 + r) * ZW + h * 64 + seg * 8;
        const v4u q = *(const v4u*)(zr + ZC_LQ), k = *(const v4u*)(zr + ZC_LK), v = *(const v4u*)(zr + ZC_LV);
        *(LAS v4u*)(Qs + r * 72 + seg * 8) = q; *(LAS v4u*)(Ks + r * 72 + seg * 8) = k;
        Vta[(seg * 8 + 0) * 72 + r] = (bf16_t)(v.x & 0xffffu); Vta[(seg * 8 + 1) * 72 + r] = (bf16_t)(v.x >> 16);
        Vta[(seg * 8 + 2) * 72 + r] = (bf16_t)(v.y & 0xffffu); Vta[(seg * 8 + 3) * 72 + r] = (bf16_t)(v.y >> 16);
        Vta[(seg * 8 + 4) * 72 + r] = (bf16_t)(v.z & 0xffffu); Vta[(seg * 8 + 5) * 72 + r] = (bf16_t)(v.z >> 16);
        Vta[(seg * 8 + 6) * 72 + r] = (bf16_t)(v.w & 0xffffu); Vta[(seg * 8 + 7) * 72 + r] = (bf16_t)(v.w >> 16);
#pragma unroll
        for (int j = 0; j < 2; ++j) { const int idx = t + 512 * j, rr = 64 + (idx >> 6), cc = idx & 63; Vta[rr * 72 + cc] = (bf16_t)(rr == 64 ? 0x3F80u : 0u); }
        if (t < 128) { const int d = t >> 6, p = t & 63; const bf16_t* zg = F.Z + (size_t)(row0 + p) * ZW;
            igS[d * 64 + p] = bf2f(zg[ZC_LI + d * 4 + h]) + F.ig_bias[l * 8 + d * 4 + h];
            lfS[d * 64 + p] = logsigf_(bf2f(zg[ZC_LF + d * 4 + h]) + F.fg_bias[l * 8 + d * 4 + h]); }
        if (t >= 128 && t < 272) chS[t - 128] = F.CHS[(size_t)((b * 4 + h) * 2) * 72 + (t - 128)];
    }
    __syncthreads();
    if (w < 2) {
        const int d = w, p = d ? 63 - lane : lane;
        const int step_of = d ? (cidx < 4 ? 3 - cidx : 39 - cidx) : cidx; float mprev = 0.f;
        for (int s = 0; s < step_of; ++s) { const int ci = d ? (s < 4 ? 3 - s : 39 - s) : s; mprev = fmaxf(chS[d * 72 + ci * 2] + mprev, chS[d * 72 + ci * 2 + 1]); }
        const float ig = igS[d * 64 + p]; float bp = lfS[d * 64 + p];
#pragma unroll
        for (int off = 1; off < 64; off <<= 1) { const float y = __shfl_up(bp, off); if (lane >= off) bp += y; }
        float mxp = ig - bp;
#pragma unroll
        for (int off = 1; off < 64; off <<= 1) { const float y = __shfl_up(mxp, off); if (lane >= off) mxp = fmaxf(mxp, y); }
        const float mxall = __shfl(mxp, 63), bl = __shfl(bp, 63);
        const float dmax = bp + mxp, wsmax = bl + mxall;
        const float mnew = fmaxf(bl + mprev, wsmax), cd = fexp(bl + mprev - mnew), e2 = fexp(wsmax - mnew);
        const float mt = fmaxf(bp + mprev, dmax);
        bS[d * 64 + p] = bp; dmS[d * 64 + p] = dmax; rS[d * 64 + p] = fexp(dmax - mt); flS[d * 64 + p] = fexp(-mt);
        eS[d * 64 + p] = fexp(bl - bp + ig - wsmax) * e2;
        const int ud = u * 2 + d; F.WI[ud * 64 + p] = 0.125f * fexp(bp + mprev - mt); if (lane == 0) F.GLM[ud] = cd; }
    __syncthreads();
    {
        const int d = t >> 8, tt = t & 255, p = tt & 63, dg = tt >> 6; const float e = eS[d * 64 + p];
#pragma unroll
        for (int i = 0; i < 16; ++i) Kte[d * 4608 + (dg * 16 + i) * 72 + p] = (bf16_t)f2bf(bf2f(Ks[p * 72 + dg * 16 + i]) * e);
#pragma unroll
        for (int k2 = 0; k2 < 2; ++k2) { const int tl = 2 * w + k2, mt = tl >> 2, nt = tl & 3;
            f32x4 acc = {0.f, 0.f, 0.f, 0.f}; acc = mma_ll<2>(Ks + mt * 16 * 72, 72, Qs + nt * 16 * 72, 72, acc, lane);
            const int n = nt * 16 + lr, m0 = mt * 16 + 4 * lq;
#pragma unroll
            for (int dd = 0; dd < 2; ++dd) { const float bn = bS[dd * 64 + n], dn = dmS[dd * 64 + n], rn = rS[dd * 64 + n]; f32x4 sv;
#pragma unroll
                for (int i = 0; i < 4; ++i) { const int m = m0 + i; const bool incl = dd == 0 ? (m <= n) : (m >= n);
                    const float arg = incl ? (bn - bS[dd * 64 + m] + igS[dd * 64 + m] - dn) : 0.f; sv[i] = incl ? 0.125f * acc[i] * fexp(arg) * rn : 0.f; }
                *(LAS v2u*)(S0 + dd * 4608 + n * 72 + m0) = pack4(sv); } }
    }
    __syncthreads();
    {
        const int d = w >> 2, ud = u * 2 + d; bf16_t* gO = F.PM + (size_t)ud * 10240; bf16_t* gB = gO + 5120;
#pragma unroll 2
        for (int k = 0; k < 10; ++k) { const int tl = (w & 3) * 10 + k; const bool iskv = tl >= 20; const int t2 = iskv ? tl - 20 : tl, mt = t2 / 5, nt = t2 % 5;
            const LAS bf16_t* Aop = (iskv ? Kte : S0) + d * 4608 + mt * 16 * 72;
            f32x4 acc = {0.f, 0.f, 0.f, 0.f}; acc = mma_ll<2>(Aop, 72, Vta + nt * 16 * 72, 72, acc, lane);
            const int n = nt * 16 + lr, m0 = mt * 16 + 4 * lq;
            if (!iskv && n == 65) {
#pragma unroll
                for (int i = 0; i < 4; ++i) acc[i] = flS[d * 64 + m0 + i]; }
            *(v2u*)((iskv ? gB : gO) + ((mt * 5 + nt) * 64 + lane) * 4) = pack4(acc); }
    }
    __syncthreads();
}

__device__ __forceinline__ void l2_touch(const void* gsrc, unsigned lds_dst) {
    unsigned keep;
    asm volatile("s_mov_b32 %0, m0\n\ts_mov_b32 m0, %2\n\ts_nop 0\n\tglobal_load_lds_dword %1, off\n\ts_mov_b32 m0, %0" : "=&s"(keep) : "v"(gsrc), "s"(lds_dst) : "memory");
}
template <int NT> struct ScanOps { bf16x8 Qf[2], Mf[2]; v2u bv[NT], ov[NT]; float gl; f32x4 wi; };
template <bool GDN, int NT> __device__ __forceinline__ void scan_load(const Frame& F, int b, int h, int dir, int wq, int lr, int lq, int s, ScanOps<NT>& o) {
    const int cidx = dir ? (s < 4 ? 3 - s : 39 - s) : s;
    const int ud = ((b * 4 + h) * 36 + cidx) * 2 + dir;
    if (GDN) {
        const bf16_t* gM = F.PG + (size_t)ud * 16384; const bf16_t* gQ = gM + 8192;
#pragma unroll
        for (int ks = 0; ks < 2; ++ks) { o.Mf[ks] = *(const bf16x8*)(gM + ((wq * 2 + ks) * 64 + lq * 16 + lr) * 8); o.Qf[ks] = *(const bf16x8*)(gQ + ((wq * 2 + ks) * 64 + lq * 16 + lr) * 8); }
    } else {
        const bf16_t* zq = F.Z + (size_t)(chunk_row0(b, cidx) + 16 * wq + lr) * ZW + ZC_LQ + h * 64;
#pragma unroll
        for (int ks = 0; ks < 2; ++ks) { o.Qf[ks] = *(const bf16x8*)(zq + 32 * ks + 8 * lq); o.Mf[ks] = o.Qf[ks]; }
    }
    const bf16_t* gB = GDN ? F.PG + (size_t)ud * 16384 + 4096 : F.PM + (size_t)ud * 10240 + 5120;
    const bf16_t* gO = GDN ? F.PG + (size_t)ud * 16384 + 12288 : F.PM + (size_t)ud * 10240;
#pragma unroll
    for (int t = 0; t < NT; ++t) { o.bv[t] = *(const v2u*)(gB + ((wq * NT + t) * 64 + lq * 16 + lr) * 4); o.ov[t] = *(const v2u*)(gO + ((wq * NT + t) * 64 + lq * 16 + lr) * 4); }
    o.gl = GDN ? F.GLG[ud] : F.GLM[ud];
    o.wi = (f32x4){1.f, 1.f, 1.f, 1.f}; if (!GDN) o.wi = *(const f32x4*)(F.WI + ud * 64 + 16 * wq + 4 * lq);
}
struct ScanFin { f32x4 pend[4]; unsigned short gz[4][4]; };
template <bool GDN> __device__ __forceinline__ void scan_fin_load(const Frame& F, int b, int h, int dir, int wq, int lr, int lq, int s, const float* PEND, ScanFin& f) {
    const int cidx = dir ? (s < 4 ? 3 - s : 39 - s) : s; const int row0 = chunk_row0(b, cidx);
    const float* pp = PEND + (size_t)((b * 4 + h) * 36 + cidx) * 4096 + (wq * 256 + lq * 16 + lr) * 4;
#pragma unroll
    for (int t = 0; t < 4; ++t) { f.pend[t] = *(const f32x4*)(pp + t * 256);
#pragma unroll
        for (int i = 0; i < 4; ++i) f.gz[t][i] = F.Z[(size_t)(row0 + 16 * wq + 4 * lq + i) * ZW + (GDN ? ZC_GZ : ZC_LO) + h * 64 + 16 * t + lr]; }
}
__device__ __forceinline__ bool scan_first(int s) { return s < 4 ? (s <= 1) : (s <= 19); }
template <bool GDN> __device__ __forceinline__ void scan_finish(const Frame& F, int b, int h, int dir, int wq, int lr, int lq, int s, float* PEND, const f32x4 (&Oin)[4], const ScanFin& f, const float (&nwv)[4]) {
    const int cidx = dir ? (s < 4 ? 3 - s : 39 - s) : s; const int row0 = chunk_row0(b, cidx);
    float* pp = PEND + (size_t)((b * 4 + h) * 36 + cidx) * 4096 + (wq * 256 + lq * 16 + lr) * 4;
    if (scan_first(s)) {
#pragma unroll
        for (int t = 0; t < 4; ++t) *(f32x4*)(pp + t * 256) = Oin[t];
    } else {
        f32x4 O[4]; float ss[4] = {0.f, 0.f, 0.f, 0.f};
#pragma unroll
        for (int t = 0; t < 4; ++t)
#pragma unroll
            for (int i = 0; i < 4; ++i) { O[t][i] = Oin[t][i] + f.pend[t][i]; ss[i] += O[t][i] * O[t][i]; }
#pragma unroll
        for (int i = 0; i < 4; ++i) ss[i] = frsq(row16_sum(ss[i]) * (1.f / 64.f) + EPS);
#pragma unroll
        for (int t = 0; t < 4; ++t) { const int dv = 16 * t + lr;
#pragma unroll
            for (int i = 0; i < 4; ++i) { const int row = row0 + 16 * wq + 4 * lq + i;
                const float g = bf2f(f.gz[t][i]);
                const float gate = GDN ? siluf_(g) : sigmoidf_(g);
                F.MIX[(size_t)row * 1024 + (GDN ? 0 : 768) + h * 64 + dv] = (bf16_t)f2bf(O[t][i] * ss[i] * nwv[t] * gate); } }
    }
}
template <bool GDN> __device__ __forceinline__ void scan_wg(const Frame& F, int l, int bh, bool nofin = false) {
    constexpr int NT = GDN ? 4 : 5;
    const int b = bh >> 2, h = bh & 3;
    const int lane = fresh_lane(), dir = F.wave >> 2, wq = F.wave & 3, lr = lane & 15, lq = lane >> 4;
    LAS bf16_t* St = (LAS bf16_t*)F.lds;
    f32x4 S[NT];
#pragma unroll
    for (int t = 0; t < NT; ++t) S[t] = (f32x4){0.f, 0.f, 0.f, 0.f};
    const float* nw = GDN ? F.gdn_norm_w + l * 64 : F.mlstm_norm_w + l * 256 + h * 64;
    float nwv[4];
#pragma unroll
    for (int t = 0; t < 4; ++t) nwv[t] = nw[16 * t + lr];
    float* PEND = F.PEND + (GDN ? (size_t)0 : (size_t)1152 * 4096);
    ScanOps<NT> cur, nxt; ScanFin fcur, fprev;
    f32x4 Oprev[4];
#pragma unroll
    for (int t = 0; t < 4; ++t) { Oprev[t] = (f32x4){0.f, 0.f, 0.f, 0.f}; fcur.pend[t] = (f32x4){0.f, 0.f, 0.f, 0.f}; fprev.pend[t] = (f32x4){0.f, 0.f, 0.f, 0.f};
#pragma unroll
        for (int i = 0; i < 4; ++i) { fcur.gz[t][i] = 0; fprev.gz[t][i] = 0; } }
    scan_load<GDN, NT>(F, b, h, dir, wq, lr, lq, 0, cur);
#pragma unroll 1
    for (int s = 0; s < 37; ++s) {
        LAS bf16_t* Sb = St + ((dir * 2 + (s & 1)) * 80) * 72;
        if (s < 36) {
#pragma unroll
            for (int t = 0; t < NT; ++t) *(LAS v2u*)(Sb + (16 * t + lr) * 72 + 16 * wq + 4 * lq) = pack4(S[t]); }
        VM_WAIT();
        __syncthreads();
        if (s > 0) {
            const int sp = s - 1;
            if (sp == 20 || sp == 2) scan_fin_load<GDN>(F, b, h, dir, wq, lr, lq, sp, PEND, fprev);
            if (!nofin) scan_finish<GDN>(F, b, h, dir, wq, lr, lq, sp, PEND, Oprev, fprev, nwv);
        }
        if (s == 36) break;
        scan_load<GDN, NT>(F, b, h, dir, wq, lr, lq, s < 35 ? s + 1 : 35, nxt);
        if (!scan_first(s) && s != 20 && s != 2) scan_fin_load<GDN>(F, b, h, dir, wq, lr, lq, s, PEND, fcur);
        f32x4 O[NT];
#pragma unroll
        for (int t = 0; t < NT; ++t) {
            const LAS bf16_t* sp = Sb + (16 * t + lr) * 72 + 8 * lq;
            const bf16x8 s0 = *(const LAS bf16x8*)sp, s1 = *(const LAS bf16x8*)(sp + 32);
            f32x4 o = {0.f, 0.f, 0.f, 0.f};
            o = __builtin_amdgcn_mfma_f32_16x16x32_bf16(cur.Qf[0], s0, o, 0, 0, 0); o = __builtin_amdgcn_mfma_f32_16x16x32_bf16(cur.Qf[1], s1, o, 0, 0, 0);
            const f32x4 bv = unpack4(cur.bv[t]), ov = unpack4(cur.ov[t]);
            if (GDN) {
                f32x4 ms = {0.f, 0.f, 0.f, 0.f};
                ms = __builtin_amdgcn_mfma_f32_16x16x32_bf16(cur.Mf[0], s0, ms, 0, 0, 0); ms = __builtin_amdgcn_mfma_f32_16x16x32_bf16(cur.Mf[1], s1, ms, 0, 0, 0);
                S[t] = S[t] * cur.gl - ms + bv; O[t] = o + ov;
            } else { S[t] = S[t] * cur.gl + bv; O[t] = o * cur.wi + ov; }
        }
        if (!GDN) {
#pragma unroll
            for (int i = 0; i < 4; ++i) { const float den = row16_bcast<0>(O[NT - 1][i]), fl = row16_bcast<1>(O[NT - 1][i]); const float dv = frcp(fmaxf(fabsf(den), fl));
#pragma unroll
                for (int t = 0; t < 4; ++t) O[t][i] *= dv; }
        }
#pragma unroll
        for (int t = 0; t < 4; ++t) Oprev[t] = O[t];
        fprev = fcur; cur = nxt;
    }
    VM_WAIT();
    __syncthreads();
}

__device__ __forceinline__ void swa_unit(const Frame& F, int l, int it) {
    const bool lat = it < 256; int b, kvh, qb;
    if (lat) { b = it >> 5; kvh = (it >> 4) & 1; qb = it & 15; } else { const int j = it - 256; b = j >> 2; kvh = (j >> 1) & 1; qb = j & 1; }
    const int t_o = F.wave * 64 + fresh_lane();
    const int t = t_o, lane = t & 63, w = __builtin_amdgcn_readfirstlane(t >> 6), lr = lane & 15, lq = lane >> 4;
    const int hq = kvh * 2 + (w >> 2), wrow = (w & 3) * 32;
    const int qrow = (lat ? b * SEQ : MLAT + b * CTXL) + qb * 128 + wrow;
    LAS bf16_t* Ksh = (LAS bf16_t*)F.lds; LAS bf16_t* Vt = Ksh + 4608; LAS bf16_t* Pw = Ksh + 9216 + w * 2304;
    bf16x8 Qf[2][2];
#pragma unroll
    for (int mt = 0; mt < 2; ++mt)
#pragma unroll
        for (int ks = 0; ks < 2; ++ks) Qf[mt][ks] = *(const bf16x8*)(F.Z + (size_t)(qrow + mt * 16 + lr) * ZW + ZC_SQ + hq * 64 + 32 * ks + 8 * lq);
    const float sk = F.sink[l * 4 + hq];
    float mi[2][4], li[2][4]; f32x4 O[2][4];
#pragma unroll
    for (int mt = 0; mt < 2; ++mt)
#pragma unroll
        for (int i = 0; i < 4; ++i) { mi[mt][i] = sk; li[mt][i] = 1.f; O[mt][i] = (f32x4){0.f, 0.f, 0.f, 0.f}; }
    const int lo = lat ? (qb == 0 ? 2 : 0) : 0, nloc = lat ? ((qb == 15 ? 4 : 6) - lo) : 0, ntile = nloc + 4;
    const int sr = t >> 3, sseg = t & 7;
    v4u kreg, vreg;
    { const int krow0 = nloc > 0 ? b * SEQ + (qb - 1) * 128 + lo * 64 : MLAT + b * CTXL;
      const bf16_t* zr = F.Z + (size_t)(krow0 + sr) * ZW + kvh * 64 + sseg * 8; kreg = *(const v4u*)(zr + ZC_SK); vreg = *(const v4u*)(zr + ZC_SV); }
#pragma unroll 1
    for (int j = 0; j < ntile; ++j) {
        const bool masked = j < nloc; const int kpos0 = (qb - 1) * 128 + (lo + j) * 64;
        __syncthreads();
        { *(LAS v4u*)(Ksh + sr * 72 + sseg * 8) = kreg;
          Vt[(sseg * 8 + 0) * 72 + sr] = (bf16_t)(vreg.x & 0xffffu); Vt[(sseg * 8 + 1) * 72 + sr] = (bf16_t)(vreg.x >> 16);
          Vt[(sseg * 8 + 2) * 72 + sr] = (bf16_t)(vreg.y & 0xffffu); Vt[(sseg * 8 + 3) * 72 + sr] = (bf16_t)(vreg.y >> 16);
          Vt[(sseg * 8 + 4) * 72 + sr] = (bf16_t)(vreg.z & 0xffffu); Vt[(sseg * 8 + 5) * 72 + sr] = (bf16_t)(vreg.z >> 16);
          Vt[(sseg * 8 + 6) * 72 + sr] = (bf16_t)(vreg.w & 0xffffu); Vt[(sseg * 8 + 7) * 72 + sr] = (bf16_t)(vreg.w >> 16); }
        if (j + 1 < ntile) { const int jn = j + 1; const int krown = jn < nloc ? b * SEQ + (qb - 1) * 128 + (lo + jn) * 64 : MLAT + b * CTXL + (jn - nloc) * 64;
            const bf16_t* zr = F.Z + (size_t)(krown + sr) * ZW + kvh * 64 + sseg * 8; kreg = *(const v4u*)(zr + ZC_SK); vreg = *(const v4u*)(zr + ZC_SV); }
        __syncthreads();
        f32x4 sc[2][4];
#pragma unroll
        for (int nt = 0; nt < 4; ++nt) { const LAS bf16_t* kp = Ksh + (nt * 16 + lr) * 72 + 8 * lq; const bf16x8 k0 = *(const LAS bf16x8*)kp, k1 = *(const LAS bf16x8*)(kp + 32);
#pragma unroll
            for (int mt = 0; mt < 2; ++mt) { f32x4 a = {0.f, 0.f, 0.f, 0.f};
                a = __builtin_amdgcn_mfma_f32_16x16x32_bf16(Qf[mt][0], k0, a, 0, 0, 0); a = __builtin_amdgcn_mfma_f32_16x16x32_bf16(Qf[mt][1], k1, a, 0, 0, 0); sc[mt][nt] = a; } }
#pragma unroll
        for (int mt = 0; mt < 2; ++mt) {
            float mx[4] = {-1e30f, -1e30f, -1e30f, -1e30f};
#pragma unroll
            for (int nt = 0; nt < 4; ++nt)
#pragma unroll
                for (int i = 0; i < 4; ++i) {
                    if (masked) { const int qpos = qb * 128 + wrow + mt * 16 + 4 * lq + i, kpos = kpos0 + nt * 16 + lr; const int dd = qpos - kpos; if (dd > 128 || dd < -128) sc[mt][nt][i] = -1e30f; }
                    mx[i] = fmaxf(mx[i], sc[mt][nt][i]); }
#pragma unroll
            for (int i = 0; i < 4; ++i) mx[i] = row16_max(mx[i]);
            float al[4], rsum[4];
#pragma unroll
            for (int i = 0; i < 4; ++i) { const float mn = fmaxf(mi[mt][i], mx[i]); al[i] = fexp(mi[mt][i] - mn); mi[mt][i] = mn; rsum[i] = 0.f; }
#pragma unroll
            for (int nt = 0; nt < 4; ++nt)
#pragma unroll
                for (int i = 0; i < 4; ++i) { const float p = fexp(sc[mt][nt][i] - mi[mt][i]); rsum[i] += p; Pw[(mt * 16 + 4 * lq + i) * 72 + nt * 16 + lr] = (bf16_t)f2bf(p); }
#pragma unroll
            for (int i = 0; i < 4; ++i) li[mt][i] = li[mt][i] * al[i] + row16_sum(rsum[i]);
#pragma unroll
            for (int nt = 0; nt < 4; ++nt)
#pragma unroll
                for (int i = 0; i < 4; ++i) O[mt][nt][i] *= al[i];
        }
        LDS_WAIT(); asm volatile("" ::: "memory");
#pragma unroll
        for (int nt = 0; nt < 4; ++nt) { const LAS bf16_t* vp = Vt + (nt * 16 + lr) * 72 + 8 * lq; const bf16x8 v0 = *(const LAS bf16x8*)vp, v1 = *(const LAS bf16x8*)(vp + 32);
#pragma unroll
            for (int mt = 0; mt < 2; ++mt) { const LAS bf16_t* pp = Pw + (mt * 16 + lr) * 72 + 8 * lq; const bf16x8 p0 = *(const LAS bf16x8*)pp, p1 = *(const LAS bf16x8*)(pp + 32);
                O[mt][nt] = __builtin_amdgcn_mfma_f32_16x16x32_bf16(p0, v0, O[mt][nt], 0, 0, 0); O[mt][nt] = __builtin_amdgcn_mfma_f32_16x16x32_bf16(p1, v1, O[mt][nt], 0, 0, 0); } }
    }
#pragma unroll
    for (int mt = 0; mt < 2; ++mt)
#pragma unroll
        for (int i = 0; i < 4; ++i) { const float inv = frcp(li[mt][i]); bf16_t* orow = F.MIX + (size_t)(qrow + mt * 16 + 4 * lq + i) * 1024 + 256 + hq * 64 + lr;
#pragma unroll
            for (int nt = 0; nt < 4; ++nt) orow[nt * 16] = (bf16_t)f2bf(O[mt][nt][i] * inv); }
    __syncthreads();
}

__device__ __forceinline__ void gmlp_unit(const Frame& F, int l, int it) {
    const int b = it / 72, c = (it >> 2) % 18, g = it & 3;
    const int r0 = c < 16 ? b * SEQ + c * 128 : MLAT + b * CTXL + (c - 16) * 128;
    const int t_o = F.wave * 64 + fresh_lane();
    const int t = t_o, lane = t & 63, w = __builtin_amdgcn_readfirstlane(t >> 6), lr = lane & 15, lq = lane >> 4;
    LAS bf16_t* Vt = (LAS bf16_t*)F.lds;
#pragma unroll
    for (int j = 0; j < 2; ++j) { const int idx = t + 512 * j, q = idx >> 3, seg = idx & 7;
        const v4u v = *(const v4u*)(F.Z + (size_t)(r0 + q) * ZW + ZC_MV + g * 64 + seg * 8);
        Vt[(seg * 8 + 0) * 136 + q] = (bf16_t)(v.x & 0xffffu); Vt[(seg * 8 + 1) * 136 + q] = (bf16_t)(v.x >> 16);
        Vt[(seg * 8 + 2) * 136 + q] = (bf16_t)(v.y & 0xffffu); Vt[(seg * 8 + 3) * 136 + q] = (bf16_t)(v.y >> 16);
        Vt[(seg * 8 + 4) * 136 + q] = (bf16_t)(v.z & 0xffffu); Vt[(seg * 8 + 5) * 136 + q] = (bf16_t)(v.z >> 16);
        Vt[(seg * 8 + 6) * 136 + q] = (bf16_t)(v.w & 0xffffu); Vt[(seg * 8 + 7) * 136 + q] = (bf16_t)(v.w >> 16); }
    __syncthreads();
    bf16x8 Af[4];
#pragma unroll
    for (int ks = 0; ks < 4; ++ks) Af[ks] = *(const bf16x8*)(F.WSP + (size_t)g * 16384 + (16 * w + lr) * 128 + 32 * ks + 8 * lq);
    f32x4 bsv = *(const f32x4*)(F.b_s + (size_t)(l * 4 + g) * 128 + 16 * w + 4 * lq);
    unsigned short uraw[4][4];
#pragma unroll
    for (int nt = 0; nt < 4; ++nt)
#pragma unroll
        for (int i = 0; i < 4; ++i) uraw[nt][i] = F.Z[(size_t)(r0 + 16 * w + 4 * lq + i) * ZW + ZC_MU + g * 64 + nt * 16 + lr];
    f32x4 accs[4];
#pragma unroll
    for (int nt = 0; nt < 4; ++nt) { f32x4 acc = {0.f, 0.f, 0.f, 0.f};
#pragma unroll
        for (int ks = 0; ks < 4; ++ks) { const bf16x8 bfr = *(const LAS bf16x8*)(Vt + (nt * 16 + lr) * 136 + 32 * ks + 8 * lq); acc = __builtin_amdgcn_mfma_f32_16x16x32_bf16(Af[ks], bfr, acc, 0, 0, 0); }
        accs[nt] = acc; }
#pragma unroll
    for (int nt = 0; nt < 4; ++nt)
#pragma unroll
        for (int i = 0; i < 4; ++i) { const int row = r0 + 16 * w + 4 * lq + i, col = g * 64 + nt * 16 + lr;
            F.MIX[(size_t)row * 1024 + 512 + col] = (bf16_t)f2bf(bf2f(uraw[nt][i]) * (accs[nt][i] + bsv[i])); }
    __syncthreads();
}

#ifndef PROBE_KIND
#define PROBE_KIND -1
#endif
#ifndef ONLY_CASE
#define ONLY_CASE -1
#endif
struct Args { const float* in[24]; float* out; unsigned char* ws; int ph_lo, ph_hi; };
constexpr int NPH = 2 + 9 * DEPTH;
__global__ void __launch_bounds__(NWAVES * 64, 2) mk_fwd(Args args) {
    extern __shared__ __attribute__((aligned(16))) unsigned char lds[];
    const int wave_s = __builtin_amdgcn_readfirstlane((int)threadIdx.x >> 6);
    const int tid_ = wave_s * 64 + fresh_lane();
    volatile LAS unsigned* MISC = (volatile LAS unsigned*)((LAS unsigned char*)lds + MISC_OFF);
    if (tid_ < 32) MISC[tid_] = 0u;
    __syncthreads();
    unsigned* barw = (unsigned*)(args.ws + WS_CTL) + CW_BAR;
    XcdBarrier bar; bar.bar = barw; bar.x = 0; bar.st = nullptr;
    const int lo = args.ph_lo, hi = args.ph_hi;
    if (hi - lo > 1) bar = xcd_barrier_post(barw, MISC + 8, tid_);

#pragma unroll 1
    for (int ph = lo; ph < hi; ++ph) {
        int zero; asm volatile("s_mov_b32 %0, 0" : "=s"(zero));
        Frame F;
        F.lds = (LAS unsigned char*)lds;
        F.wave = wave_s;
        F.G = gridDim.x; F.gw = blockIdx.x * NWAVES + F.wave; F.NGW = F.G * NWAVES;
        const float* const* inp = args.in + zero;
        F.x = inp[0]; F.c = inp[1]; F.ctx = inp[2]; F.cctx = inp[3]; F.ada_w = inp[4]; F.ada_b = inp[5]; F.norm1_w = inp[6]; F.norm2_w = inp[7];
        F.w_in = inp[8]; F.w_out = inp[9]; F.conv_w = inp[10]; F.a_log = inp[11]; F.dt_bias = inp[12]; F.gdn_norm_w = inp[13]; F.sink = inp[14];
        F.w_s = inp[15]; F.b_s = inp[16]; F.gmlp_norm_w = inp[17]; F.ig_bias = inp[18]; F.fg_bias = inp[19]; F.mlstm_norm_w = inp[20];
        F.w1 = inp[21]; F.w2 = inp[22]; F.final_w = inp[23];
        unsigned char* ws = args.ws + zero;
        F.out = args.out + zero; F.ws = ws;
        F.MOD = (float*)(ws + WS_MOD); F.XC = (float*)(ws + WS_XC); F.CHS = (float*)(ws + WS_CHS); F.GLG = (float*)(ws + WS_GLG); F.GLM = F.GLG + 2304; F.WI = F.GLG + 4608;
        F.PEND = (float*)(ws + WS_H); F.SLAB = (float*)(ws + WS_SLAB);
        F.H = (bf16_t*)(ws + WS_H); F.MIX = (bf16_t*)(ws + WS_MIX); F.Z = (bf16_t*)(ws + WS_Z); F.PG = (bf16_t*)(ws + WS_PG); F.PM = (bf16_t*)(ws + WS_PM); F.HID = (bf16_t*)(ws + WS_HID);
        int kind, l;
        if (ph == 0) { kind = 0; l = 0; } else if (ph == NPH - 1) { kind = 10; l = DEPTH - 1; } else { l = (ph - 1) / 9; kind = 1 + (ph - 1) % 9; }
        const bool last = (l == DEPTH - 1);
        { unsigned char* wb = ws + (size_t)(l & 1) * WSET_STRIDE;
          F.WIN = (bf16_t*)(wb + WS_WIN); F.WOUT = (bf16_t*)(wb + WS_WOUT); F.W1 = (bf16_t*)(wb + WS_W1); F.W2 = (bf16_t*)(wb + WS_W2); F.WSP = (bf16_t*)(wb + WS_WSP); }
        const int Mrows = last ? MLAT : MALL;
        const int nrep = (kind == PROBE_KIND) ? 2 : 1;
#pragma unroll 1
        for (int rep = 0; rep < nrep; ++rep) {
        if (rep) xcd_barrier(bar, wave_s * 64 + fresh_lane());
        switch (kind) {
        case 0: if (ONLY_CASE >= 0 && ONLY_CASE != 0) break; phase_mod(F); break;
        case 1: if (ONLY_CASE >= 0 && ONLY_CASE != 1) break; convert_weights(F, l, F.gw, F.NGW); phase_norm(F, l, 0, MALL, (l > 0 && !rep) ? NSPLIT_2 : 0, F.MOD + (size_t)((l > 0 ? l - 1 : 0) * 9 + 8) * 6144 + 5 * 1024); break;
        case 2: if (ONLY_CASE >= 0 && ONLY_CASE != 2) break; { pg8::Gemm g{F.H, F.WIN, MALL, ZW, D, D, D}; pg8::StaticOrder S; S.init(MALL, ZW, D, F.G, (int)blockIdx.x);
                  pg8::EpiBf16<0> E{F.Z, ZW}; pg8::gemm_phase<pg8::EpiBf16<0>, pg8::StaticOrder, true, true, true>(F.lds, g, S, E, wave_s * 64 + fresh_lane()); } break;
        case 3: if (ONLY_CASE >= 0 && ONLY_CASE != 3) break; for (int rg = blockIdx.x; rg < MALL / 16 + 288; rg += F.G) { if (rg < MALL / 16) ew_unit(F, l, rg); else chs_unit(F, l, rg - MALL / 16); } break;
        case 4: if (ONLY_CASE >= 0 && ONLY_CASE != 4) break; for (int it = blockIdx.x; it < 2304; it += F.G) { if (it < 1152) { if (!rep) gdn_prep_unit(F, l, it); else if (PROBE_SUB != 2) gdn_prep_unit(F, l, it, PROBE_SUB >= 10 ? PROBE_SUB - 10 : 99, (bf16_t*)(F.ws + WS_H)); } else { if (!rep || PROBE_SUB != 1) mlstm_prep_unit(F, l, it - 1152); } } break;
        case 5: if (ONLY_CASE >= 0 && ONLY_CASE != 5) break; { const int bx = blockIdx.x;
                  if (bx < 32) { if (!rep || PROBE_SUB == 0 || PROBE_SUB == 1 || PROBE_SUB == 5) scan_wg<true>(F, l, bx, rep && PROBE_SUB == 5); }
                  else if (bx < 64) { if (!rep || PROBE_SUB == 0 || PROBE_SUB == 1 || PROBE_SUB == 4 || PROBE_SUB == 5) scan_wg<false>(F, l, bx - 32, rep && PROBE_SUB == 5); }
                  else for (int it = bx - 64; it < 288 + 576; it += F.G - 64) { if (it < 288) { if (!rep || PROBE_SUB == 0 || PROBE_SUB == 2) swa_unit(F, l, it); } else { if (!rep || PROBE_SUB == 0 || PROBE_SUB == 3) gmlp_unit(F, l, it - 288); } } } break;
        case 6: case 9: { if (ONLY_CASE >= 0 && ONLY_CASE != 6) break; const bool isout = (kind == 6);
                  const int Kd = isout ? D : FF;
                  pg8::Gemm g{isout ? F.MIX : F.HID, isout ? F.WOUT : F.W2, MLAT, D, Kd, Kd, Kd}; pg8::StaticOrder S; S.init(MLAT, D, Kd, F.G, (int)blockIdx.x);
                  if (!last) S.add_split(MCTX / 256, isout ? NSPLIT_OUT : NSPLIT_2, Kd);
                  pg8::EpiResid E{rep ? (float*)(F.ws + WS_H) : F.out, rep ? (float*)(F.ws + WS_H) + (size_t)MLAT * 1024 : F.XC, F.MOD + (size_t)l * 9 * 6144 + (isout ? 2 : 5) * 1024, (float*)(F.ws + WS_SLAB)};
                  pg8::gemm_phase<pg8::EpiResid, pg8::StaticOrder, true, true>(F.lds, g, S, E, wave_s * 64 + fresh_lane()); } break;
        case 7: if (ONLY_CASE >= 0 && ONLY_CASE != 7) break; phase_norm(F, l, 1, Mrows, (!last && !rep) ? NSPLIT_OUT : 0, F.MOD + (size_t)(l * 9 + 8) * 6144 + 2 * 1024); break;
        case 8: if (ONLY_CASE >= 0 && ONLY_CASE != 8) break; { pg8::Gemm g{F.H, F.W1, Mrows, FF, D, D, D}; pg8::StaticOrder S; S.init(Mrows, FF, D, F.G, (int)blockIdx.x);
                  pg8::EpiBf16<1> E{F.HID, FF}; pg8::gemm_phase<pg8::EpiBf16<1>, pg8::StaticOrder, true, true, true>(F.lds, g, S, E, wave_s * 64 + fresh_lane()); } break;
        default: { const bool poison = (hi - lo > 1) && (__hip_atomic_load(barw + XB_TMO, __ATOMIC_RELAXED, __HIP_MEMORY_SCOPE_AGENT) != 0u); phase_final(F, poison); } break;
        }
        }
        if (ph + 1 < hi) xcd_barrier(bar, wave_s * 64 + fresh_lane());
    }
}

extern "C" void kernel_launch(void* const* d_in, const int* in_sizes, int n_in, void* d_out, int out_size, void* d_ws, size_t ws_size, hipStream_t stream) {
    static int grid = 0;
    if (grid == 0) {
        if (n_in != 24 || out_size != MLAT * D || ws_size < WS_END) { fprintf(stderr, "kernel_launch: unexpected shapes: n_in %d out %d ws %zu (need %zu)\n", n_in, out_size, ws_size, (size_t)WS_END); grid = -1; return; }
        int dev = 0, cus = 0, per_cu = 0;
        if (hipGetDevice(&dev) != hipSuccess || hipDeviceGetAttribute(&cus, hipDeviceAttributeMultiprocessorCount, dev) != hipSuccess) { grid = -1; return; }
        if (hipFuncSetAttribute((const void*)mk_fwd, hipFuncAttributeMaxDynamicSharedMemorySize, LDS_BYTES) != hipSuccess) { fprintf(stderr, "kernel_launch: hipFuncSetAttribute failed\n"); grid = -1; return; }
        if (hipOccupancyMaxActiveBlocksPerMultiprocessor(&per_cu, (const void*)mk_fwd, NWAVES * 64, LDS_BYTES) != hipSuccess || per_cu < 1) { fprintf(stderr, "kernel_launch: occupancy query says %d\n", per_cu); grid = -1; return; }
        (void)hipGetLastError();
        grid = cus;
        if (grid < 128) { fprintf(stderr, "kernel_launch: device too small (%d CUs)\n", grid); grid = -1; return; }
    }
    if (grid < 0) return;
    (void)hipMemsetAsync((char*)d_ws + WS_CTL, 0, CTL_ZERO_BYTES, stream);
    Args a{};
    for (int i = 0; i < 24; ++i) a.in[i] = (const float*)d_in[i];
    a.out = (float*)d_out; a.ws = (unsigned char*)d_ws;
#if MK_PER_PHASE
    for (int p = 0; p < NPH; ++p) { a.ph_lo = p; a.ph_hi = p + 1; hipLaunchKernelGGL(mk_fwd, dim3(grid), dim3(NWAVES * 64), LDS_BYTES, stream, a); }
#else
    a.ph_lo = 0; a.ph_hi = NPH;
    void* kargs[] = {&a};
    hipError_t e = hipLaunchCooperativeKernel((const void*)mk_fwd, dim3(grid), dim3(NWAVES * 64), kargs, LDS_BYTES, stream);
    if (e != hipSuccess) fprintf(stderr, "kernel_launch: cooperative launch failed: %s (grid %d)\n", hipGetErrorString(e), grid);
#endif
}
```

Baseline: 3.491 ms.

## Deepen scan prefetch pipeline, precompute gates, bf16 pending buffers, static SWA/gMLP split

The chunk scan loop is unrolled by six and rotates three operand buffers, so chunk loads are issued two steps ahead. Waits now use explicit partial vmcnt counts instead of a full drain. Gate activations (silu/sigmoid) move into the elementwise unit and are written back to Z, and the pending partial outputs are stored as bf16 instead of fp32. This removes transcendental work and memory traffic from the serial scan, at the cost of some precision and more register pressure. SWA and gMLP units get a fixed assignment when the grid is 256, frame pointer setup moves into each phase, and probe-only skip paths are added.

```diff
diff --git a/kernel.hip b/kernel.hip
--- a/kernel.hip
+++ b/kernel.hip
@@ -522,6 +522,14 @@
             p[0] = (bf16_t)f2bf(t1 * 0.125f); p[32] = (bf16_t)f2bf(t2 * 0.125f);
         }
     }
+    { v4u gr[2]; bf16_t* gp[2];
+#pragma unroll
+      for (int j = 0; j < 2; ++j) { const int g = tid + 512 * j, rr = g >> 6, seg = g & 63; gp[j] = F.Z + (size_t)(r0 + rr) * ZW + (seg < 32 ? ZC_GZ + seg * 8 : ZC_LO + (seg - 32) * 8); gr[j] = *(const v4u*)gp[j]; }
+#pragma unroll
+      for (int j = 0; j < 2; ++j) { const bool isz = ((tid + 512 * j) & 63) < 32; v4u o; unsigned* oi = (unsigned*)&o; const unsigned* gi = (const unsigned*)&gr[j];
+#pragma unroll
+          for (int e = 0; e < 4; ++e) { const float a = bflo(gi[e]), bb = bfhi(gi[e]); const float sa = sigmoidf_(a), sb = sigmoidf_(bb); oi[e] = isz ? pk2(a * sa, bb * sb) : pk2(sa, sb); }
+          *(v4u*)gp[j] = o; } }
     v2u ur[2], vr[2];
 #pragma unroll
     for (int j = 0; j < 2; ++j) { const bf16_t* zr = F.Z + (size_t)(r0 + 2 * wave_ + j) * ZW + 4 * lane_; ur[j] = *(const v2u*)(zr + ZC_MU); vr[j] = *(const v2u*)(zr + ZC_MV); }
@@ -687,6 +695,7 @@
                 *(LAS v2u*)(o0 + n * 72 + m0) = pack4(acc); *(LAS v2u*)(o1 + n * 72 + m0) = pack4(dv); }
         }
         __syncthreads();
+        if (stop == 6) { __syncthreads(); continue; }
         {
             const int prod = w >> 1; bf16_t* gout = PGo + (size_t)ud * 16384 + prod * 4096;
             const LAS bf16_t* Aop = prod == 0 ? WTd : prod == 1 ? Kt : prod == 2 ? WT : Ad;
@@ -697,7 +706,7 @@
                 const int n = nt * 16 + lr, m0 = mt * 16 + 4 * lq;
                 if (prod == 2) { const f32x4 qv = unpack4(*(const LAS v2u*)(Qs + n * 72 + m0)); const float e = 0.125f * fexp(gcS[d * 64 + n]); acc = qv * e - acc; }
                 const int off = (prod == 0 || prod == 2) ? ((nt * 2 + (mt >> 1)) * 64 + ((mt & 1) * 2 + (lq >> 1)) * 16 + lr) * 8 + 4 * (lq & 1) : ((mt * 4 + nt) * 64 + lane) * 4;
-                *(v2u*)(gout + off) = pack4(acc); }
+                if (stop != 7) *(v2u*)(gout + off) = pack4(acc); else asm volatile("" :: "v"(acc)); }
         }
         if (t == 0 && PGo == F.PG) F.GLG[ud] = fexp(tot);
         __syncthreads();
@@ -804,28 +813,29 @@
     o.gl = GDN ? F.GLG[ud] : F.GLM[ud];
     o.wi = (f32x4){1.f, 1.f, 1.f, 1.f}; if (!GDN) o.wi = *(const f32x4*)(F.WI + ud * 64 + 16 * wq + 4 * lq);
 }
-struct ScanFin { f32x4 pend[4]; unsigned short gz[4][4]; };
+struct ScanFin { v2u pend[4]; unsigned short gz[4][4]; };
 template <bool GDN> __device__ __forceinline__ void scan_fin_load(const Frame& F, int b, int h, int dir, int wq, int lr, int lq, int s, const float* PEND, ScanFin& f) {
     const int cidx = dir ? (s < 4 ? 3 - s : 39 - s) : s; const int row0 = chunk_row0(b, cidx);
-    const float* pp = PEND + (size_t)((b * 4 + h) * 36 + cidx) * 4096 + (wq * 256 + lq * 16 + lr) * 4;
-#pragma unroll
-    for (int t = 0; t < 4; ++t) { f.pend[t] = *(const f32x4*)(pp + t * 256);
+    const float* pp = PEND + (size_t)((b * 4 + h) * 36 + cidx) * 4096 + (wq * 256 + lq * 16 + lr) * 2;
+#pragma unroll
+    for (int t = 0; t < 4; ++t) { f.pend[t] = *(const v2u*)(pp + t * 128);
 #pragma unroll
         for (int i = 0; i < 4; ++i) f.gz[t][i] = F.Z[(size_t)(row0 + 16 * wq + 4 * lq + i) * ZW + (GDN ? ZC_GZ : ZC_LO) + h * 64 + 16 * t + lr]; }
 }
 __device__ __forceinline__ bool scan_first(int s) { return s < 4 ? (s <= 1) : (s <= 19); }
 template <bool GDN> __device__ __forceinline__ void scan_finish(const Frame& F, int b, int h, int dir, int wq, int lr, int lq, int s, float* PEND, const f32x4 (&Oin)[4], const ScanFin& f, const float (&nwv)[4]) {
     const int cidx = dir ? (s < 4 ? 3 - s : 39 - s) : s; const int row0 = chunk_row0(b, cidx);
-    float* pp = PEND + (size_t)((b * 4 + h) * 36 + cidx) * 4096 + (wq * 256 + lq * 16 + lr) * 4;
+    float* pp = PEND + (size_t)((b * 4 + h) * 36 + cidx) * 4096 + (wq * 256 + lq * 16 + lr) * 2;
     if (scan_first(s)) {
 #pragma unroll
-        for (int t = 0; t < 4; ++t) *(f32x4*)(pp + t * 256) = Oin[t];
+        for (int t = 0; t < 4; ++t) *(v2u*)(pp + t * 128) = pack4(Oin[t]);
     } else {
         f32x4 O[4]; float ss[4] = {0.f, 0.f, 0.f, 0.f};
 #pragma unroll
         for (int t = 0; t < 4; ++t)
-#pragma unroll
-            for (int i = 0; i < 4; ++i) { O[t][i] = Oin[t][i] + f.pend[t][i]; ss[i] += O[t][i] * O[t][i]; }
+            { const f32x4 pv = unpack4(f.pend[t]);
+#pragma unroll
+            for (int i = 0; i < 4; ++i) { O[t][i] = Oin[t][i] + pv[i]; ss[i] += O[t][i] * O[t][i]; } }
 #pragma unroll
         for (int i = 0; i < 4; ++i) ss[i] = frsq(row16_sum(ss[i]) * (1.f / 64.f) + EPS);
 #pragma unroll
@@ -833,11 +843,51 @@
 #pragma unroll
             for (int i = 0; i < 4; ++i) { const int row = row0 + 16 * wq + 4 * lq + i;
                 const float g = bf2f(f.gz[t][i]);
-                const float gate = GDN ? siluf_(g) : sigmoidf_(g);
-                F.MIX[(size_t)row * 1024 + (GDN ? 0 : 768) + h * 64 + dv] = (bf16_t)f2bf(O[t][i] * ss[i] * nwv[t] * gate); } }
-    }
-}
-template <bool GDN> __device__ __forceinline__ void scan_wg(const Frame& F, int l, int bh, bool nofin = false) {
+                F.MIX[(size_t)row * 1024 + (GDN ? 0 : 768) + h * 64 + dv] = (bf16_t)f2bf(O[t][i] * ss[i] * nwv[t] * g); } }
+    }
+}
+template <bool GDN, int NT> __device__ __forceinline__ bool scan_step(const Frame& F, int b, int h, int dir, int wq, int lane, int s, LAS bf16_t* St, float* PEND, const float (&nwv)[4],
+                                                                      f32x4 (&S)[NT], f32x4 (&Oprev)[4], const ScanOps<NT>& use, ScanOps<NT>& ld, ScanFin& fin, bool nofin) {
+    const int lr = lane & 15, lq = lane >> 4;
+    LAS bf16_t* Sb = St + ((dir * 2 + (s & 1)) * 80) * 72;
+    if (s < 36) {
+#pragma unroll
+        for (int t = 0; t < NT; ++t) *(LAS v2u*)(Sb + (16 * t + lr) * 72 + 16 * wq + 4 * lq) = pack4(S[t]); }
+    if (GDN) asm volatile("s_waitcnt vmcnt(33)" ::: "memory"); else asm volatile("s_waitcnt vmcnt(34)" ::: "memory");
+    __syncthreads();
+    if (s > 0) {
+        const int sp = s - 1;
+        if (sp == 20 || sp == 2) { asm volatile("s_waitcnt vmcnt(0)" ::: "memory"); scan_fin_load<GDN>(F, b, h, dir, wq, lr, lq, sp, PEND, fin); }
+        if (!nofin) scan_finish<GDN>(F, b, h, dir, wq, lr, lq, sp, PEND, Oprev, fin, nwv);
+    }
+    if (s == 36) return false;
+    scan_fin_load<GDN>(F, b, h, dir, wq, lr, lq, s < 35 ? s + 1 : 35, PEND, fin);
+    scan_load<GDN, NT>(F, b, h, dir, wq, lr, lq, s < 34 ? s + 2 : 35, ld);
+    f32x4 O[NT];
+#pragma unroll
+    for (int t = 0; t < NT; ++t) {
+        const LAS bf16_t* sp2 = Sb + (16 * t + lr) * 72 + 8 * lq;
+        const bf16x8 s0 = *(const LAS bf16x8*)sp2, s1 = *(const LAS bf16x8*)(sp2 + 32);
+        f32x4 o = {0.f, 0.f, 0.f, 0.f};
+        o = __builtin_amdgcn_mfma_f32_16x16x32_bf16(use.Qf[0], s0, o, 0, 0, 0); o = __builtin_amdgcn_mfma_f32_16x16x32_bf16(use.Qf[1], s1, o, 0, 0, 0);
+        const f32x4 bv = unpack4(use.bv[t]), ov = unpack4(use.ov[t]);
+        if (GDN) {
+            f32x4 ms = {0.f, 0.f, 0.f, 0.f};
+            ms = __builtin_amdgcn_mfma_f32_16x16x32_bf16(use.Mf[0], s0, ms, 0, 0, 0); ms = __builtin_amdgcn_mfma_f32_16x16x32_bf16(use.Mf[1], s1, ms, 0, 0, 0);
+            S[t] = S[t] * use.gl - ms + bv; O[t] = o + ov;
+        } else { S[t] = S[t] * use.gl + bv; O[t] = o * use.wi + ov; }
+    }
+    if (!GDN) {
+#pragma unroll
+        for (int i = 0; i < 4; ++i) { const float den = row16_bcast<0>(O[NT - 1][i]), fl = row16_bcast<1>(O[NT - 1][i]); const float dv = frcp(fmaxf(fabsf(den), fl));
+#pragma unroll
+            for (int t = 0; t < 4; ++t) O[t][i] *= dv; }
+    }
+#pragma unroll
+    for (int t = 0; t < 4; ++t) Oprev[t] = O[t];
+    return true;
+}
+template <bool GDN> __device__ __forceinline__ void scan_wg(const Frame& F, int l, int bh, bool nofin = false, int ko = 0) {
     constexpr int NT = GDN ? 4 : 5;
     const int b = bh >> 2, h = bh & 3;
     const int lane = fresh_lane(), dir = F.wave >> 2, wq = F.wave & 3, lr = lane & 15, lq = lane >> 4;
@@ -850,58 +900,28 @@
 #pragma unroll
     for (int t = 0; t < 4; ++t) nwv[t] = nw[16 * t + lr];
     float* PEND = F.PEND + (GDN ? (size_t)0 : (size_t)1152 * 4096);
-    ScanOps<NT> cur, nxt; ScanFin fcur, fprev;
+    ScanOps<NT> A0, A1, A2; ScanFin F0, F1;
     f32x4 Oprev[4];
 #pragma unroll
-    for (int t = 0; t < 4; ++t) { Oprev[t] = (f32x4){0.f, 0.f, 0.f, 0.f}; fcur.pend[t] = (f32x4){0.f, 0.f, 0.f, 0.f}; fprev.pend[t] = (f32x4){0.f, 0.f, 0.f, 0.f};
-#pragma unroll
-        for (int i = 0; i < 4; ++i) { fcur.gz[t][i] = 0; fprev.gz[t][i] = 0; } }
-    scan_load<GDN, NT>(F, b, h, dir, wq, lr, lq, 0, cur);
+    for (int t = 0; t < 4; ++t) { Oprev[t] = (f32x4){0.f, 0.f, 0.f, 0.f}; F0.pend[t] = (v2u){0u, 0u}; F1.pend[t] = (v2u){0u, 0u};
+#pragma unroll
+        for (int i = 0; i < 4; ++i) { F0.gz[t][i] = 0; F1.gz[t][i] = 0; } }
+    scan_load<GDN, NT>(F, b, h, dir, wq, lr, lq, 0, A0);
+    scan_load<GDN, NT>(F, b, h, dir, wq, lr, lq, 1, A1);
 #pragma unroll 1
-    for (int s = 0; s < 37; ++s) {
-        LAS bf16_t* Sb = St + ((dir * 2 + (s & 1)) * 80) * 72;
-        if (s < 36) {
-#pragma unroll
-            for (int t = 0; t < NT; ++t) *(LAS v2u*)(Sb + (16 * t + lr) * 72 + 16 * wq + 4 * lq) = pack4(S[t]); }
-        VM_WAIT();
-        __syncthreads();
-        if (s > 0) {
-            const int sp = s - 1;
-            if (sp == 20 || sp == 2) scan_fin_load<GDN>(F, b, h, dir, wq, lr, lq, sp, PEND, fprev);
-            if (!nofin) scan_finish<GDN>(F, b, h, dir, wq, lr, lq, sp, PEND, Oprev, fprev, nwv);
-        }
-        if (s == 36) break;
-        scan_load<GDN, NT>(F, b, h, dir, wq, lr, lq, s < 35 ? s + 1 : 35, nxt);
-        if (!scan_first(s) && s != 20 && s != 2) scan_fin_load<GDN>(F, b, h, dir, wq, lr, lq, s, PEND, fcur);
-        f32x4 O[NT];
-#pragma unroll
-        for (int t = 0; t < NT; ++t) {
-            const LAS bf16_t* sp = Sb + (16 * t + lr) * 72 + 8 * lq;
-            const bf16x8 s0 = *(const LAS bf16x8*)sp, s1 = *(const LAS bf16x8*)(sp + 32);
-            f32x4 o = {0.f, 0.f, 0.f, 0.f};
-            o = __builtin_amdgcn_mfma_f32_16x16x32_bf16(cur.Qf[0], s0, o, 0, 0, 0); o = __builtin_amdgcn_mfma_f32_16x16x32_bf16(cur.Qf[1], s1, o, 0, 0, 0);
-            const f32x4 bv = unpack4(cur.bv[t]), ov = unpack4(cur.ov[t]);
-            if (GDN) {
-                f32x4 ms = {0.f, 0.f, 0.f, 0.f};
-                ms = __builtin_amdgcn_mfma_f32_16x16x32_bf16(cur.Mf[0], s0, ms, 0, 0, 0); ms = __builtin_amdgcn_mfma_f32_16x16x32_bf16(cur.Mf[1], s1, ms, 0, 0, 0);
-                S[t] = S[t] * cur.gl - ms + bv; O[t] = o + ov;
-            } else { S[t] = S[t] * cur.gl + bv; O[t] = o * cur.wi + ov; }
-        }
-        if (!GDN) {
-#pragma unroll
-            for (int i = 0; i < 4; ++i) { const float den = row16_bcast<0>(O[NT - 1][i]), fl = row16_bcast<1>(O[NT - 1][i]); const float dv = frcp(fmaxf(fabsf(den), fl));
-#pragma unroll
-                for (int t = 0; t < 4; ++t) O[t][i] *= dv; }
-        }
-#pragma unroll
-        for (int t = 0; t < 4; ++t) Oprev[t] = O[t];
-        fprev = fcur; cur = nxt;
+    for (int s6 = 0; s6 < 42; s6 += 6) {
+        if (!scan_step<GDN, NT>(F, b, h, dir, wq, lane, s6 + 0, St, PEND, nwv, S, Oprev, A0, A2, F1, nofin)) break;
+        if (!scan_step<GDN, NT>(F, b, h, dir, wq, lane, s6 + 1, St, PEND, nwv, S, Oprev, A1, A0, F0, nofin)) break;
+        if (!scan_step<GDN, NT>(F, b, h, dir, wq, lane, s6 + 2, St, PEND, nwv, S, Oprev, A2, A1, F1, nofin)) break;
+        if (!scan_step<GDN, NT>(F, b, h, dir, wq, lane, s6 + 3, St, PEND, nwv, S, Oprev, A0, A2, F0, nofin)) break;
+        if (!scan_step<GDN, NT>(F, b, h, dir, wq, lane, s6 + 4, St, PEND, nwv, S, Oprev, A1, A0, F1, nofin)) break;
+        if (!scan_step<GDN, NT>(F, b, h, dir, wq, lane, s6 + 5, St, PEND, nwv, S, Oprev, A2, A1, F0, nofin)) break;
     }
     VM_WAIT();
     __syncthreads();
 }
 
-__device__ __forceinline__ void swa_unit(const Frame& F, int l, int it) {
+__device__ __forceinline__ void swa_unit(const Frame& F, int l, int it, int ko = 0) {
     const bool lat = it < 256; int b, kvh, qb;
     if (lat) { b = it >> 5; kvh = (it >> 4) & 1; qb = it & 15; } else { const int j = it - 256; b = j >> 2; kvh = (j >> 1) & 1; qb = j & 1; }
     const int t_o = F.wave * 64 + fresh_lane();
@@ -937,12 +957,14 @@
         if (j + 1 < ntile) { const int jn = j + 1; const int krown = jn < nloc ? b * SEQ + (qb - 1) * 128 + (lo + jn) * 64 : MLAT + b * CTXL + (jn - nloc) * 64;
             const bf16_t* zr = F.Z + (size_t)(krown + sr) * ZW + kvh * 64 + sseg * 8; kreg = *(const v4u*)(zr + ZC_SK); vreg = *(const v4u*)(zr + ZC_SV); }
         __syncthreads();
+        if (ko >= 3) continue;
         f32x4 sc[2][4];
 #pragma unroll
         for (int nt = 0; nt < 4; ++nt) { const LAS bf16_t* kp = Ksh + (nt * 16 + lr) * 72 + 8 * lq; const bf16x8 k0 = *(const LAS bf16x8*)kp, k1 = *(const LAS bf16x8*)(kp + 32);
 #pragma unroll
             for (int mt = 0; mt < 2; ++mt) { f32x4 a = {0.f, 0.f, 0.f, 0.f};
                 a = __builtin_amdgcn_mfma_f32_16x16x32_bf16(Qf[mt][0], k0, a, 0, 0, 0); a = __builtin_amdgcn_mfma_f32_16x16x32_bf16(Qf[mt][1], k1, a, 0, 0, 0); sc[mt][nt] = a; } }
+        if (ko >= 2) { asm volatile("" :: "v"(sc[0][0]), "v"(sc[0][1]), "v"(sc[0][2]), "v"(sc[0][3]), "v"(sc[1][0]), "v"(sc[1][1]), "v"(sc[1][2]), "v"(sc[1][3])); continue; }
 #pragma unroll
         for (int mt = 0; mt < 2; ++mt) {
             float mx[4] = {-1e30f, -1e30f, -1e30f, -1e30f};
@@ -975,6 +997,7 @@
             for (int mt = 0; mt < 2; ++mt) { const LAS bf16_t* pp = Pw + (mt * 16 + lr) * 72 + 8 * lq; const bf16x8 p0 = *(const LAS bf16x8*)pp, p1 = *(const LAS bf16x8*)(pp + 32);
                 O[mt][nt] = __builtin_amdgcn_mfma_f32_16x16x32_bf16(p0, v0, O[mt][nt], 0, 0, 0); O[mt][nt] = __builtin_amdgcn_mfma_f32_16x16x32_bf16(p1, v1, O[mt][nt], 0, 0, 0); } }
     }
+    if (ko == 0)
 #pragma unroll
     for (int mt = 0; mt < 2; ++mt)
 #pragma unroll
@@ -1049,46 +1072,42 @@
         F.wave = wave_s;
         F.G = gridDim.x; F.gw = blockIdx.x * NWAVES + F.wave; F.NGW = F.G * NWAVES;
         const float* const* inp = args.in + zero;
-        F.x = inp[0]; F.c = inp[1]; F.ctx = inp[2]; F.cctx = inp[3]; F.ada_w = inp[4]; F.ada_b = inp[5]; F.norm1_w = inp[6]; F.norm2_w = inp[7];
-        F.w_in = inp[8]; F.w_out = inp[9]; F.conv_w = inp[10]; F.a_log = inp[11]; F.dt_bias = inp[12]; F.gdn_norm_w = inp[13]; F.sink = inp[14];
-        F.w_s = inp[15]; F.b_s = inp[16]; F.gmlp_norm_w = inp[17]; F.ig_bias = inp[18]; F.fg_bias = inp[19]; F.mlstm_norm_w = inp[20];
-        F.w1 = inp[21]; F.w2 = inp[22]; F.final_w = inp[23];
         unsigned char* ws = args.ws + zero;
-        F.out = args.out + zero; F.ws = ws;
-        F.MOD = (float*)(ws + WS_MOD); F.XC = (float*)(ws + WS_XC); F.CHS = (float*)(ws + WS_CHS); F.GLG = (float*)(ws + WS_GLG); F.GLM = F.GLG + 2304; F.WI = F.GLG + 4608;
-        F.PEND = (float*)(ws + WS_H); F.SLAB = (float*)(ws + WS_SLAB);
-        F.H = (bf16_t*)(ws + WS_H); F.MIX = (bf16_t*)(ws + WS_MIX); F.Z = (bf16_t*)(ws + WS_Z); F.PG = (bf16_t*)(ws + WS_PG); F.PM = (bf16_t*)(ws + WS_PM); F.HID = (bf16_t*)(ws + WS_HID);
+        F.ws = ws;
         int kind, l;
         if (ph == 0) { kind = 0; l = 0; } else if (ph == NPH - 1) { kind = 10; l = DEPTH - 1; } else { l = (ph - 1) / 9; kind = 1 + (ph - 1) % 9; }
         const bool last = (l == DEPTH - 1);
-        { unsigned char* wb = ws + (size_t)(l & 1) * WSET_STRIDE;
-          F.WIN = (bf16_t*)(wb + WS_WIN); F.WOUT = (bf16_t*)(wb + WS_WOUT); F.W1 = (bf16_t*)(wb + WS_W1); F.W2 = (bf16_t*)(wb + WS_W2); F.WSP = (bf16_t*)(wb + WS_WSP); }
         const int Mrows = last ? MLAT : MALL;
+        unsigned char* wb = ws + (size_t)(l & 1) * WSET_STRIDE;
         const int nrep = (kind == PROBE_KIND) ? 2 : 1;
 #pragma unroll 1
         for (int rep = 0; rep < nrep; ++rep) {
         if (rep) xcd_barrier(bar, wave_s * 64 + fresh_lane());
         switch (kind) {
-        case 0: if (ONLY_CASE >= 0 && ONLY_CASE != 0) break; phase_mod(F); break;
-        case 1: if (ONLY_CASE >= 0 && ONLY_CASE != 1) break; convert_weights(F, l, F.gw, F.NGW); phase_norm(F, l, 0, MALL, (l > 0 && !rep) ? NSPLIT_2 : 0, F.MOD + (size_t)((l > 0 ? l - 1 : 0) * 9 + 8) * 6144 + 5 * 1024); break;
-        case 2: if (ONLY_CASE >= 0 && ONLY_CASE != 2) break; { pg8::Gemm g{F.H, F.WIN, MALL, ZW, D, D, D}; pg8::StaticOrder S; S.init(MALL, ZW, D, F.G, (int)blockIdx.x);
+        case 0: if (ONLY_CASE >= 0 && ONLY_CASE != 0) break;  F.c = inp[1]; F.cctx = inp[3]; F.ada_w = inp[4]; F.ada_b = inp[5]; F.MOD = (float*)(ws + WS_MOD); phase_mod(F); break;
+        case 1: if (ONLY_CASE >= 0 && ONLY_CASE != 1) break;  F.x = inp[0]; F.ctx = inp[2]; F.norm1_w = inp[6]; F.w_in = inp[8]; F.w_out = inp[9]; F.w_s = inp[15]; F.w1 = inp[21]; F.w2 = inp[22]; F.out = args.out + zero; F.MOD = (float*)(ws + WS_MOD); F.XC = (float*)(ws + WS_XC); F.H = (bf16_t*)(ws + WS_H); F.SLAB = (float*)(ws + WS_SLAB); convert_weights(F, l, F.gw, F.NGW); phase_norm(F, l, 0, MALL, (l > 0 && !rep) ? NSPLIT_2 : 0, F.MOD + (size_t)((l > 0 ? l - 1 : 0) * 9 + 8) * 6144 + 5 * 1024); break;
+        case 2: if (ONLY_CASE >= 0 && ONLY_CASE != 2) break;  F.H = (bf16_t*)(ws + WS_H); F.WIN = (bf16_t*)(wb + WS_WIN); F.Z = (bf16_t*)(ws + WS_Z); { pg8::Gemm g{F.H, F.WIN, MALL, ZW, D, D, D}; pg8::StaticOrder S; S.init(MALL, ZW, D, F.G, (int)blockIdx.x);
                   pg8::EpiBf16<0> E{F.Z, ZW}; pg8::gemm_phase<pg8::EpiBf16<0>, pg8::StaticOrder, true, true, true>(F.lds, g, S, E, wave_s * 64 + fresh_lane()); } break;
-        case 3: if (ONLY_CASE >= 0 && ONLY_CASE != 3) break; for (int rg = blockIdx.x; rg < MALL / 16 + 288; rg += F.G) { if (rg < MALL / 16) ew_unit(F, l, rg); else chs_unit(F, l, rg - MALL / 16); } break;
-        case 4: if (ONLY_CASE >= 0 && ONLY_CASE != 4) break; for (int it = blockIdx.x; it < 2304; it += F.G) { if (it < 1152) { if (!rep) gdn_prep_unit(F, l, it); else if (PROBE_SUB != 2) gdn_prep_unit(F, l, it, PROBE_SUB >= 10 ? PROBE_SUB - 10 : 99, (bf16_t*)(F.ws + WS_H)); } else { if (!rep || PROBE_SUB != 1) mlstm_prep_unit(F, l, it - 1152); } } break;
-        case 5: if (ONLY_CASE >= 0 && ONLY_CASE != 5) break; { const int bx = blockIdx.x;
-                  if (bx < 32) { if (!rep || PROBE_SUB == 0 || PROBE_SUB == 1 || PROBE_SUB == 5) scan_wg<true>(F, l, bx, rep && PROBE_SUB == 5); }
-                  else if (bx < 64) { if (!rep || PROBE_SUB == 0 || PROBE_SUB == 1 || PROBE_SUB == 4 || PROBE_SUB == 5) scan_wg<false>(F, l, bx - 32, rep && PROBE_SUB == 5); }
-                  else for (int it = bx - 64; it < 288 + 576; it += F.G - 64) { if (it < 288) { if (!rep || PROBE_SUB == 0 || PROBE_SUB == 2) swa_unit(F, l, it); } else { if (!rep || PROBE_SUB == 0 || PROBE_SUB == 3) gmlp_unit(F, l, it - 288); } } } break;
-        case 6: case 9: { if (ONLY_CASE >= 0 && ONLY_CASE != 6) break; const bool isout = (kind == 6);
+        case 3: if (ONLY_CASE >= 0 && ONLY_CASE != 3) break;  F.Z = (bf16_t*)(ws + WS_Z); F.gmlp_norm_w = inp[17]; F.ig_bias = inp[18]; F.fg_bias = inp[19]; F.CHS = (float*)(ws + WS_CHS); for (int rg = blockIdx.x; rg < MALL / 16 + 288; rg += F.G) { if (rg < MALL / 16) ew_unit(F, l, rg); else chs_unit(F, l, rg - MALL / 16); } break;
+        case 4: if (ONLY_CASE >= 0 && ONLY_CASE != 4) break;  F.Z = (bf16_t*)(ws + WS_Z); F.conv_w = inp[10]; F.a_log = inp[11]; F.dt_bias = inp[12]; F.ig_bias = inp[18]; F.fg_bias = inp[19]; F.CHS = (float*)(ws + WS_CHS); F.GLG = (float*)(ws + WS_GLG); F.GLM = F.GLG + 2304; F.WI = F.GLG + 4608; F.PG = (bf16_t*)(ws + WS_PG); F.PM = (bf16_t*)(ws + WS_PM); for (int it = blockIdx.x; it < 2304; it += F.G) { if (it < 1152) { if (!rep) gdn_prep_unit(F, l, it); else if (PROBE_SUB != 2) gdn_prep_unit(F, l, it, PROBE_SUB >= 10 ? PROBE_SUB - 10 : 99, (bf16_t*)(F.ws + WS_H)); } else { if (!rep || PROBE_SUB != 1) mlstm_prep_unit(F, l, it - 1152); } } break;
+        case 5: if (ONLY_CASE >= 0 && ONLY_CASE != 5) break;  F.Z = (bf16_t*)(ws + WS_Z); F.PG = (bf16_t*)(ws + WS_PG); F.PM = (bf16_t*)(ws + WS_PM); F.GLG = (float*)(ws + WS_GLG); F.GLM = F.GLG + 2304; F.WI = F.GLG + 4608; F.PEND = (float*)(ws + WS_H); F.MIX = (bf16_t*)(ws + WS_MIX); F.gdn_norm_w = inp[13]; F.mlstm_norm_w = inp[20]; F.sink = inp[14]; F.b_s = inp[16]; F.WSP = (bf16_t*)(wb + WS_WSP); { const int bx = blockIdx.x;
+                  if (bx < 32) { if (!rep || PROBE_SUB == 0 || PROBE_SUB == 1 || (PROBE_SUB >= 5 && PROBE_SUB <= 8)) scan_wg<true>(F, l, bx, rep && PROBE_SUB >= 5, rep ? PROBE_SUB - 5 : 0); }
+                  else if (bx < 64) { if (!rep || PROBE_SUB == 0 || PROBE_SUB == 1 || PROBE_SUB == 4 || (PROBE_SUB >= 5 && PROBE_SUB <= 8)) scan_wg<false>(F, l, bx - 32, rep && PROBE_SUB >= 5, rep ? PROBE_SUB - 5 : 0); }
+                  else if (F.G == 256) {
+                      const int k = bx - 64;
+                      if (!rep || PROBE_SUB == 0 || PROBE_SUB == 2 || PROBE_SUB >= 9) { swa_unit(F, l, k, rep && PROBE_SUB >= 9 ? PROBE_SUB - 8 : 0); if (k < 96) swa_unit(F, l, k + 192, rep && PROBE_SUB >= 9 ? PROBE_SUB - 8 : 0); }
+                      if (!rep || PROBE_SUB == 0 || PROBE_SUB == 3) { if (k < 96) gmlp_unit(F, l, k); else for (int j = 0; j < 5; ++j) gmlp_unit(F, l, 96 + (k - 96) * 5 + j); }
+                  } else for (int it = bx - 64; it < 288 + 576; it += F.G - 64) { if (it < 288) swa_unit(F, l, it); else gmlp_unit(F, l, it - 288); } } break;
+        case 6: case 9: { if (ONLY_CASE >= 0 && ONLY_CASE != 6) break; F.MIX = (bf16_t*)(ws + WS_MIX); F.HID = (bf16_t*)(ws + WS_HID); F.WOUT = (bf16_t*)(wb + WS_WOUT); F.W2 = (bf16_t*)(wb + WS_W2); F.out = args.out + zero; F.XC = (float*)(ws + WS_XC); F.MOD = (float*)(ws + WS_MOD);  const bool isout = (kind == 6);
                   const int Kd = isout ? D : FF;
                   pg8::Gemm g{isout ? F.MIX : F.HID, isout ? F.WOUT : F.W2, MLAT, D, Kd, Kd, Kd}; pg8::StaticOrder S; S.init(MLAT, D, Kd, F.G, (int)blockIdx.x);
                   if (!last) S.add_split(MCTX / 256, isout ? NSPLIT_OUT : NSPLIT_2, Kd);
                   pg8::EpiResid E{rep ? (float*)(F.ws + WS_H) : F.out, rep ? (float*)(F.ws + WS_H) + (size_t)MLAT * 1024 : F.XC, F.MOD + (size_t)l * 9 * 6144 + (isout ? 2 : 5) * 1024, (float*)(F.ws + WS_SLAB)};
                   pg8::gemm_phase<pg8::EpiResid, pg8::StaticOrder, true, true>(F.lds, g, S, E, wave_s * 64 + fresh_lane()); } break;
-        case 7: if (ONLY_CASE >= 0 && ONLY_CASE != 7) break; phase_norm(F, l, 1, Mrows, (!last && !rep) ? NSPLIT_OUT : 0, F.MOD + (size_t)(l * 9 + 8) * 6144 + 2 * 1024); break;
-        case 8: if (ONLY_CASE >= 0 && ONLY_CASE != 8) break; { pg8::Gemm g{F.H, F.W1, Mrows, FF, D, D, D}; pg8::StaticOrder S; S.init(Mrows, FF, D, F.G, (int)blockIdx.x);
+        case 7: if (ONLY_CASE >= 0 && ONLY_CASE != 7) break;  F.norm2_w = inp[7]; F.out = args.out + zero; F.MOD = (float*)(ws + WS_MOD); F.XC = (float*)(ws + WS_XC); F.H = (bf16_t*)(ws + WS_H); F.SLAB = (float*)(ws + WS_SLAB); phase_norm(F, l, 1, Mrows, (!last && !rep) ? NSPLIT_OUT : 0, F.MOD + (size_t)(l * 9 + 8) * 6144 + 2 * 1024); break;
+        case 8: if (ONLY_CASE >= 0 && ONLY_CASE != 8) break;  F.H = (bf16_t*)(ws + WS_H); F.W1 = (bf16_t*)(wb + WS_W1); F.HID = (bf16_t*)(ws + WS_HID); { pg8::Gemm g{F.H, F.W1, Mrows, FF, D, D, D}; pg8::StaticOrder S; S.init(Mrows, FF, D, F.G, (int)blockIdx.x);
                   pg8::EpiBf16<1> E{F.HID, FF}; pg8::gemm_phase<pg8::EpiBf16<1>, pg8::StaticOrder, true, true, true>(F.lds, g, S, E, wave_s * 64 + fresh_lane()); } break;
-        default: { const bool poison = (hi - lo > 1) && (__hip_atomic_load(barw + XB_TMO, __ATOMIC_RELAXED, __HIP_MEMORY_SCOPE_AGENT) != 0u); phase_final(F, poison); } break;
+        default: { F.out = args.out + zero; F.final_w = inp[23]; const bool poison = (hi - lo > 1) && (__hip_atomic_load(barw + XB_TMO, __ATOMIC_RELAXED, __HIP_MEMORY_SCOPE_AGENT) != 0u); phase_final(F, poison); } break;
         }
         }
         if (ph + 1 < hi) xcd_barrier(bar, wave_s * 64 + fresh_lane());
```

After: 3.407 ms. 2.4% less time.
